# Optimization experiments

Measured on AMD Instinct MI355X. Metric: run time of the kernel, lower is better.

Reference implementation:

```python
"""Two-layer hybrid residual trunk for a streaming encoder (chunk-causal, CHUNK=64 frames).

Each layer: adaLN-modulated RMSNorm -> one combined input projection whose columns are
partitioned among three parallel head groups (RWKV-7 time mixing, chunked gated linear
attention, chunkwise retention) -> per-group transforms -> concatenation over head groups
-> one output projection -> gated residual add; then adaLN-modulated RMSNorm -> SwiGLU
FFN -> gated residual add. Final RMSNorm.

Inputs:  x (BATCH, SEQ, D_MODEL) float32, c (BATCH, D_MODEL) float32, per-layer parameters
         stacked along a leading DEPTH axis (value-residual parameters along DEPTH-1).
Output:  (BATCH, SEQ, D_MODEL).
"""
import jax, jax.numpy as jnp
from jax import lax
import numpy as np

D_MODEL = 1024
BATCH = 4
SEQ = 4096
DEPTH = 2

CHUNK = 64
EPS = 1e-6
HEAD_DV = 64
RWKV_WIDTH = D_MODEL // 2
RWKV_HEADS = RWKV_WIDTH // HEAD_DV
RWKV_N = HEAD_DV
RWKV_DECAY_LORA = 64
RWKV_AAA_LORA = 64
RWKV_MV_LORA = 32
RWKV_GATE_LORA = 128
RWKV_GN_EPS = 64e-5
GLA_WIDTH = D_MODEL // 4
GLA_HEADS = GLA_WIDTH // HEAD_DV
GLA_DK = HEAD_DV // 2
GLA_GATE_LORA = 16
GLA_GATE_TAU = 16.0
RET_WIDTH = D_MODEL - RWKV_WIDTH - GLA_WIDTH
RET_HEADS = RET_WIDTH // HEAD_DV
RET_DK = HEAD_DV // 2
ROPE_BASE = 10000.0
MIX_WIDTH = RWKV_WIDTH + GLA_WIDTH + RET_WIDTH
IN_SIZES = (RWKV_WIDTH, RWKV_WIDTH, RWKV_WIDTH,
            GLA_HEADS * GLA_DK, GLA_HEADS * GLA_DK, GLA_WIDTH, GLA_WIDTH,
            RET_HEADS * RET_DK, RET_HEADS * RET_DK, RET_WIDTH, RET_WIDTH)
D_IN = sum(IN_SIZES)
D_FF = -(-8 * D_MODEL // (3 * 256)) * 256


def _token_shift(x):
    return jnp.pad(x, ((0, 0), (1, 0), (0, 0)))[:, :-1, :]


def _rmsnorm(x, g):
    x32 = x.astype(jnp.float32)
    y = x32 * lax.rsqrt(jnp.mean(x32 * x32, axis=-1, keepdims=True) + EPS)
    return (y * g.astype(jnp.float32)).astype(x.dtype)


def _head_layernorm(y, eps):
    mu = jnp.mean(y, axis=-1, keepdims=True)
    yc = y - mu
    return yc * lax.rsqrt(jnp.mean(yc * yc, axis=-1, keepdims=True) + eps)


def _rope_tables(seq):
    half = RET_DK // 2
    inv_freq = ROPE_BASE ** (-jnp.arange(half, dtype=jnp.float32) / half)
    ang = jnp.arange(seq, dtype=jnp.float32)[:, None] * inv_freq[None, :]
    return jnp.cos(ang), jnp.sin(ang)


def _rope(x, cos, sin):
    half = x.shape[-1] // 2
    x1, x2 = x[..., :half], x[..., half:]
    c, s = cos[None, :, None, :], sin[None, :, None, :]
    return jnp.concatenate([x1 * c - x2 * s, x2 * c + x1 * s], axis=-1)


def _rwkv7_mixer(h, r, k, v, v_first, mu_rkv, mu_x, w0, w1, w2, a0, a1, a2,
                 g1, g2, k_k, k_a, r_k, ln_g, ln_b, vres):
    """RWKV-7 time mixing on the group's projected r, k, v. Returns (y [B,S,512], v)."""
    f32 = jnp.float32
    h = h.astype(f32)
    B, S, _ = h.shape
    H, N = RWKV_HEADS, RWKV_N
    dh = _token_shift(h) - h
    xw = h + dh * mu_x[0]
    xa = h + dh * mu_x[1]
    xg = h + dh * mu_x[2]
    r = r + (_token_shift(r) - r) * mu_rkv[0]
    k = k + (_token_shift(k) - k) * mu_rkv[1]
    v = v + (_token_shift(v) - v) * mu_rkv[2]
    w = -jax.nn.softplus(-(w0 + jnp.tanh(xw @ w1) @ w2)) - 0.5
    decay = jnp.exp(-jnp.exp(w))
    a = jax.nn.sigmoid(a0 + (xa @ a1) @ a2)
    g = jax.nn.sigmoid(xg @ g1) @ g2
    kk = (k * k_k).reshape(B, S, H, N)
    kk = kk / jnp.maximum(jnp.sqrt(jnp.sum(kk * kk, axis=-1, keepdims=True)), 1e-12)
    k = k * (1.0 + (a - 1.0) * k_a)
    if vres is not None:
        mu_v, v0, v1, v2 = vres
        xv = h + dh * mu_v
        v = v + (v_first - v) * jax.nn.sigmoid(v0 + (xv @ v1) @ v2)

    def to_tm(t):
        return jnp.moveaxis(t.reshape(B, S, H, N), 1, 0)

    xs = (to_tm(r), to_tm(decay), to_tm(k), to_tm(v), jnp.moveaxis(kk, 1, 0), to_tm(a))

    def step(state, inp):
        r_t, w_t, k_t, v_t, kk_t, a_t = inp
        s_kk = jnp.einsum('bhvk,bhk->bhv', state, kk_t)
        state = (state * w_t[:, :, None, :]
                 - s_kk[..., None] * (kk_t * a_t)[:, :, None, :]
                 + v_t[..., None] * k_t[:, :, None, :])
        return state, jnp.einsum('bhvk,bhk->bhv', state, r_t)

    _, y = lax.scan(step, jnp.zeros((B, H, N, N), f32), xs)
    y = jnp.moveaxis(y, 0, 1)
    y = _head_layernorm(y, RWKV_GN_EPS).reshape(B, S, H * N) * ln_g + ln_b
    rh, kh, vh = (t.reshape(B, S, H, N) for t in (r, k, v))
    bonus = jnp.sum(rh * kh * r_k, axis=-1, keepdims=True) * vh
    return (y + bonus.reshape(B, S, H * N)) * g, v


def _gla_mixer(h, q, k, v, gate, a1, a2, ab, ln_g):
    """Chunked gated linear attention, chunk-causal (full within own chunk). -> [B,S,256]."""
    f32 = jnp.float32
    h = h.astype(f32)
    B, S, _ = h.shape
    NC, H, DK, DV = S // CHUNK, GLA_HEADS, GLA_DK, HEAD_DV
    log_a = jax.nn.log_sigmoid((h @ a1) @ a2 + ab) / GLA_GATE_TAU

    def chunked(t, d):
        return t.reshape(B, NC, CHUNK, H, d).transpose(1, 0, 3, 2, 4)

    qc = chunked(q * DK ** -0.5, DK)
    kc = chunked(k, DK)
    vc = chunked(v, DV)
    bc = jnp.cumsum(chunked(log_a, DK), axis=3)
    b_end = bc[:, :, :, -1:, :]
    kv = jnp.einsum('nbhcd,nbhce->nbhde', kc * jnp.exp(b_end - bc), vc)

    def step(state, inp):
        kv_c, dec_c = inp
        return state * dec_c[..., None] + kv_c, state

    _, s_prev = lax.scan(step, jnp.zeros((B, H, DK, DV), f32), (kv, jnp.exp(b_end[:, :, :, 0, :])))
    inter = jnp.einsum('nbhcd,nbhde->nbhce', qc * jnp.exp(bc), s_prev)

    def intra(blk):
        q_, k_, v_, b_ = blk
        dec = jnp.exp(-jnp.abs(b_[:, :, :, None, :] - b_[:, :, None, :, :]))
        att = jnp.sum(q_[:, :, :, None, :] * k_[:, :, None, :, :] * dec, axis=-1)
        return jnp.einsum('bhnm,bhme->bhne', att, v_)

    o = inter + lax.map(intra, (qc, kc, vc, bc))
    o = o.transpose(1, 0, 3, 2, 4).reshape(B, S, H, DV)
    o = o * lax.rsqrt(jnp.mean(o * o, axis=-1, keepdims=True) + EPS) * ln_g
    return o.reshape(B, S, H * DV) * jax.nn.silu(gate)


def _retention_mixer(q, k, v, gate, cos, sin):
    """Multi-scale retention, chunkwise-recurrent form, chunk-causal. -> [B,S,256]."""
    f32 = jnp.float32
    B, S, _ = q.shape
    NC, H, DK, DV = S // CHUNK, RET_HEADS, RET_DK, HEAD_DV
    qh = _rope(q.reshape(B, S, H, DK), cos, sin) * DK ** -0.5
    kh = _rope(k.reshape(B, S, H, DK), cos, sin)
    log_gamma = jnp.log1p(-(2.0 ** (-5.0 - jnp.arange(H, dtype=f32))))
    pos = jnp.arange(CHUNK, dtype=f32)
    intra_dec = jnp.exp(log_gamma[:, None, None] * jnp.abs(pos[:, None] - pos[None, :]))
    k_dec = jnp.exp(log_gamma[None, :] * (CHUNK - 1.0 - pos)[:, None])
    q_dec = jnp.exp(log_gamma[None, :] * (pos + 1.0)[:, None])
    chunk_dec = jnp.exp(log_gamma * CHUNK)
    qc = qh.reshape(B, NC, CHUNK, H, DK)
    kc = kh.reshape(B, NC, CHUNK, H, DK)
    vc = v.reshape(B, NC, CHUNK, H, DV)
    scores = jnp.einsum('bnchd,bnmhd->bnhcm', qc, kc) * intra_dec
    intra = jnp.einsum('bnhcm,bnmhe->bnche', scores, vc)
    kv = jnp.einsum('bnmhd,bnmhe->nbhde', kc * k_dec[:, :, None], vc)

    def step(state, kv_c):
        return state * chunk_dec[:, None, None] + kv_c, state

    _, s_prev = lax.scan(step, jnp.zeros((B, H, DK, DV), f32), kv)
    inter = jnp.einsum('bnchd,nbhde->bnche', qc * q_dec[:, :, None], s_prev)
    o = _head_layernorm((intra + inter).reshape(B, S, H, DV), EPS)
    return o.reshape(B, S, H * DV) * jax.nn.silu(gate)


def setup_inputs(seed: int = 0) -> dict:
    key = jax.random.key(seed)
    ks = iter(jax.random.split(key, 48))
    f32 = jnp.float32

    def nrm(shape, scale):
        return jax.random.normal(next(ks), shape, f32) * scale

    def unif(shape, lo, hi):
        return jax.random.uniform(next(ks), shape, f32, lo, hi)

    L, D, RW = DEPTH, D_MODEL, RWKV_WIDTH
    return {
        'x': nrm((BATCH, SEQ, D), 1.0),
        'c': nrm((BATCH, D), 1.0),
        'ada_w': nrm((L, D, 6 * D), 0.02),
        'ada_b': nrm((L, 6 * D), 0.01),
        'norm1_g': 1.0 + nrm((L, D), 0.02),
        'norm2_g': 1.0 + nrm((L, D), 0.02),
        'w_in': nrm((L, D, D_IN), D ** -0.5),
        'w_out': nrm((L, MIX_WIDTH, D), MIX_WIDTH ** -0.5),
        'rk_mu_rkv': unif((L, 3, RW), 0.0, 1.0),
        'rk_mu_x': unif((L, 3, D), 0.0, 1.0),
        'rk_w0': unif((L, RW), -6.0, 1.0),
        'rk_w1': nrm((L, D, RWKV_DECAY_LORA), D ** -0.5),
        'rk_w2': nrm((L, RWKV_DECAY_LORA, RW), 0.1),
        'rk_a0': nrm((L, RW), 0.5),
        'rk_a1': nrm((L, D, RWKV_AAA_LORA), D ** -0.5),
        'rk_a2': nrm((L, RWKV_AAA_LORA, RW), 0.1),
        'rk_g1': nrm((L, D, RWKV_GATE_LORA), D ** -0.5),
        'rk_g2': nrm((L, RWKV_GATE_LORA, RW), RWKV_GATE_LORA ** -0.5),
        'rk_k_k': 0.85 + nrm((L, RW), 0.05),
        'rk_k_a': 1.0 + nrm((L, RW), 0.05),
        'rk_r_k': nrm((L, RWKV_HEADS, RWKV_N), 0.1),
        'rk_ln_g': 1.0 + nrm((L, RW), 0.02),
        'rk_ln_b': nrm((L, RW), 0.01),
        'rk_mu_v': unif((L - 1, D), 0.0, 1.0),
        'rk_v0': nrm((L - 1, RW), 0.5),
        'rk_v1': nrm((L - 1, D, RWKV_MV_LORA), D ** -0.5),
        'rk_v2': nrm((L - 1, RWKV_MV_LORA, RW), 0.1),
        'gla_a1': nrm((L, D, GLA_GATE_LORA), D ** -0.5),
        'gla_a2': nrm((L, GLA_GATE_LORA, GLA_HEADS * GLA_DK), GLA_GATE_LORA ** -0.5),
        'gla_ab': nrm((L, GLA_HEADS * GLA_DK), 0.1),
        'gla_ln_g': 1.0 + nrm((L, HEAD_DV), 0.02),
        'ffn_w_gate': nrm((L, D, D_FF), D ** -0.5),
        'ffn_w_up': nrm((L, D, D_FF), D ** -0.5),
        'ffn_w_down': nrm((L, D_FF, D), D_FF ** -0.5),
        'norm_f_g': 1.0 + nrm((D,), 0.02),
    }


def reference(x, c, ada_w, ada_b, norm1_g, norm2_g, w_in, w_out,
              rk_mu_rkv, rk_mu_x, rk_w0, rk_w1, rk_w2, rk_a0, rk_a1, rk_a2,
              rk_g1, rk_g2, rk_k_k, rk_k_a, rk_r_k, rk_ln_g, rk_ln_b,
              rk_mu_v, rk_v0, rk_v1, rk_v2,
              gla_a1, gla_a2, gla_ab, gla_ln_g,
              ffn_w_gate, ffn_w_up, ffn_w_down, norm_f_g):
    f32 = jnp.float32
    S = x.shape[1]
    cos, sin = _rope_tables(S)
    splits = np.cumsum(IN_SIZES)[:-1].tolist()
    cond = jax.nn.silu(c)
    v_first = None
    for l in range(DEPTH):
        mod = (cond @ ada_w[l] + ada_b[l])[:, None, :]
        sh1, sc1, gt1, sh2, sc2, gt2 = jnp.split(mod, 6, axis=-1)
        h = _rmsnorm(x, norm1_g[l]) * (1.0 + sc1) + sh1
        (rw_r, rw_k, rw_v, gl_q, gl_k, gl_v, gl_g,
         rt_q, rt_k, rt_v, rt_g) = jnp.split((h @ w_in[l]).astype(f32), splits, axis=-1)
        vres = None if l == 0 else (rk_mu_v[l - 1], rk_v0[l - 1], rk_v1[l - 1], rk_v2[l - 1])
        y_a, v_l = _rwkv7_mixer(h, rw_r, rw_k, rw_v, v_first, rk_mu_rkv[l], rk_mu_x[l],
                                rk_w0[l], rk_w1[l], rk_w2[l], rk_a0[l], rk_a1[l], rk_a2[l],
                                rk_g1[l], rk_g2[l], rk_k_k[l], rk_k_a[l], rk_r_k[l],
                                rk_ln_g[l], rk_ln_b[l], vres)
        if l == 0:
            v_first = v_l
        y_b = _gla_mixer(h, gl_q, gl_k, gl_v, gl_g, gla_a1[l], gla_a2[l], gla_ab[l], gla_ln_g[l])
        y_c = _retention_mixer(rt_q, rt_k, rt_v, rt_g, cos, sin)
        y = jnp.concatenate([y_a, y_b, y_c], axis=-1).astype(x.dtype) @ w_out[l]
        x = x + gt1 * y
        h = _rmsnorm(x, norm2_g[l]) * (1.0 + sc2) + sh2
        x = x + gt2 * ((jax.nn.silu(h @ ffn_w_gate[l]) * (h @ ffn_w_up[l])) @ ffn_w_down[l])
    return _rmsnorm(x, norm_f_g)
```

## Files before the change

kernel.hip:

```cpp
#include <hip/hip_runtime.h>
#include <hip/hip_cooperative_groups.h>
#include <cstdio>
#include <cstdint>
namespace cg = cooperative_groups;
#ifndef MK_MULTI
#define MK_MULTI 0
#endif
__device__ __forceinline__ int ltid() { int t = threadIdx.x; asm volatile("" : "+v"(t)); return t; }
__device__ __forceinline__ int lbid() { int b = blockIdx.x; asm volatile("" : "+s"(b)); return b; }
namespace pg8 {
#define PG8_LAS __attribute__((address_space(3)))
typedef unsigned short bf16_t;
typedef short bf16x8 __attribute__((ext_vector_type(8)));
typedef float f32x4 __attribute__((ext_vector_type(4)));
typedef unsigned u32x4 __attribute__((ext_vector_type(4)));
constexpr int BM = 256, BK = 64, HALF = 128, HTB = HALF * BK * 2  , STAGE_BYTES = 8 * HTB, NXCD = 8, WGM = 8;

__host__ __device__ __forceinline__ int lds_byte(int r, int c) { const int st = (r >> 4) * 2 + (c >> 5), rr = r & 15, cc = c & 31, ob = rr * 64 + cc * 2; return st * 1024 + (ob ^ (((ob >> 9) & 1) << 5)); }
__host__ __device__ __forceinline__ void stage_rc(int b, int& R, int& C) { const int st = b / 1024, sb = b % 1024, swz = sb ^ (((sb >> 9) & 1) << 5); R = (st >> 1) * 16 + swz / 64; C = (st & 1) * 32 + (swz % 64) / 2; }
__host__ __device__ __forceinline__ int perm32(int rho) { const int n = rho >> 4, i = rho & 15; return 8 * (i >> 2) + 4 * n + (i & 3); }

struct Unit { int pm, pn; };
struct Gemm { const bf16_t* A; const bf16_t* Bt; int M, N, K, lda; };

struct StaticOrder {
    int nM, nN, nwg, G, c;
    __host__ __device__ void init(int M, int N, int G_, int c_) { nM = M / BM; nN = N / BM; nwg = nM * nN; G = G_; c = c_; }
    __host__ __device__ bool next(int i, Unit& u) const {
        const long L = (long)i * G + c; if (L >= nwg) return false;
        int wgid = (int)L; { const int q = nwg / NXCD, r = nwg % NXCD, xcd = wgid % NXCD, off = wgid / NXCD; wgid = (xcd < r ? xcd * (q + 1) : r * (q + 1) + (xcd - r) * q) + off; }
        const int nig = WGM * nN, gid = wgid / nig, fm = gid * WGM, gsz = (nM - fm) < WGM ? (nM - fm) : WGM;
        u.pm = fm + ((wgid % nig) % gsz); u.pn = (wgid % nig) / gsz; return true;
    }
    __device__ __forceinline__ void a_ready(const Unit&) const {}
    __device__ __forceinline__ void done(const Unit&) const {}
};

__device__ __forceinline__ unsigned cvt_pk_bf16(float lo, float hi) { unsigned r; asm volatile("v_cvt_pk_bf16_f32 %0, %1, %2" : "=v"(r) : "v"(lo), "v"(hi)); return r; }
typedef float f32x2 __attribute__((ext_vector_type(2)));
__device__ __forceinline__ f32x2 gelu_pk(f32x2 v) {
    const f32x2 av = __builtin_elementwise_abs(v), d = av * 0.2316418882f + 1.0f;
    f32x2 t; t.x = __builtin_amdgcn_rcpf(d.x); t.y = __builtin_amdgcn_rcpf(d.y);
    f32x2 q = t * 0.5307027145f + (-0.7265760135f); q = q * t + 0.7107068705f; q = q * t + (-0.142248368f); q = q * t + 0.127414796f; q = q * t;
    const f32x2 s = (v * v) * (-0.72134752044f);
    f32x2 e; e.x = __builtin_amdgcn_exp2f(s.x); e.y = __builtin_amdgcn_exp2f(s.y);
    const f32x2 m = v * (q * e), r = v - m;
    f32x2 o; o.x = v.x < 0.f ? m.x : r.x; o.y = v.y < 0.f ? m.y : r.y; return o;
}

template <int ACT  > struct EpiBf16 {
    static constexpr bool PERM = true, AFTER_DRAIN = false; static_assert(ACT == 0 || ACT == 1, "EpiBf16: ACT is 0 (none) or 1 (gelu_pk)");
    bf16_t* O; int ldc; const float* bias; int split_cols; size_t split_stride; float scale0;
    __device__ __forceinline__ void operator()(const f32x4 (&acc)[2][2][4][2], const Unit& u, int wr, int wc, int fr, int fq) const {
        const int row0 = u.pm * BM + wr * 64 + fr; int colt = u.pn * BM; bf16_t* base = O;
        float sc = 1.f; if (split_cols) { const int t = colt / split_cols; base += (size_t)t * split_stride; colt -= t * split_cols; if (t == 0) sc = scale0; }
        const int col0 = colt + wc * 32 + 8 * fq, bcol0 = u.pn * BM + wc * 32 + 8 * fq;
        f32x4 bv[2][2];
#pragma unroll
        for (int bj = 0; bj < 2; ++bj)
#pragma unroll
            for (int n = 0; n < 2; ++n) bv[bj][n] = bias ? *(const f32x4*)(bias + bcol0 + bj * HALF + 4 * n) : (f32x4){0.f, 0.f, 0.f, 0.f};
#pragma unroll
        for (int ai = 0; ai < 2; ++ai)
#pragma unroll
            for (int m = 0; m < 4; ++m) { bf16_t* rowp = base + (size_t)(row0 + ai * HALF + m * 16) * ldc + col0;
#pragma unroll
                for (int bj = 0; bj < 2; ++bj) { f32x4 v0 = acc[ai][bj][m][0] + bv[bj][0], v1 = acc[ai][bj][m][1] + bv[bj][1];
                    if (ACT == 1) { f32x2 a = gelu_pk((f32x2){v0[0], v0[1]}), b = gelu_pk((f32x2){v0[2], v0[3]}), c = gelu_pk((f32x2){v1[0], v1[1]}), d = gelu_pk((f32x2){v1[2], v1[3]});
                        v0 = (f32x4){a.x, a.y, b.x, b.y}; v1 = (f32x4){c.x, c.y, d.x, d.y}; }
                    v0 = v0 * sc; v1 = v1 * sc; u32x4 w; w.x = cvt_pk_bf16(v0[0], v0[1]); w.y = cvt_pk_bf16(v0[2], v0[3]); w.z = cvt_pk_bf16(v1[0], v1[1]); w.w = cvt_pk_bf16(v1[2], v1[3]);
                    *(u32x4*)(rowp + bj * HALF) = w; } }
    }
};
template <class Epi, class Sched, bool ALIGN_EPI = false, bool SP2 = false>
__device__ __forceinline__ void gemm_phase(PG8_LAS unsigned char* lds, const Gemm g, const Sched& S, const Epi& E) {
    const int tid = ltid(), wid = __builtin_amdgcn_readfirstlane(tid >> 6), lane = tid & 63, wr = wid >> 2, wc = wid & 3, fr = lane & 15, fq = lane >> 4;
    const int K = g.K, nt = K / BK;
    unsigned voffA[2], voffB[2];
#pragma unroll
    for (int i = 0; i < 2; ++i) { int R, C; stage_rc(tid * 16 + i * 8192, R, C); const int Rb = Epi::PERM ? ((R & ~31) + perm32(R & 31)) : R;
        voffA[i] = (unsigned)(R * g.lda + C) * 2u; voffB[i] = (unsigned)(Rb * K + C) * 2u; }
    const size_t kstep = (size_t)(BK * 2);
    const size_t hstep = (size_t)HALF * K * 2;
    const size_t tstep = 2 * hstep; const size_t hstepA = (size_t)HALF * g.lda * 2, tstepA = 2 * hstepA;
    const unsigned ldsw = (unsigned)wid * 1024u;
    const int aoff = lds_byte(wr * 64 + fr, fq * 8), boff = lds_byte(wc * 32 + fr, fq * 8);
#define PG8_SA(b, h) (((b) * 2 + (h)) * HTB)
#define PG8_SB(b, h) ((4 + (b) * 2 + (h)) * HTB)
#define PG8_STAGE(bufoff, gbase, voff) do { _Pragma("unroll") for (int _i = 0; _i < 2; ++_i) \
        __builtin_amdgcn_global_load_lds((const unsigned*)((const char*)(gbase) + (voff)[_i]), (PG8_LAS unsigned*)(lds + (bufoff) + ldsw + _i * 8192), 16, 0, 0); } while (0)
#define PG8_LDA(dst, b, h) do { _Pragma("unroll") for (int m = 0; m < 4; ++m) _Pragma("unroll") for (int k = 0; k < 2; ++k) dst[m][k] = *(const PG8_LAS bf16x8*)(lds + PG8_SA(b, h) + aoff + m * 2048 + k * 1024); } while (0)
#define PG8_LDB(dst, b, h) do { _Pragma("unroll") for (int n = 0; n < 2; ++n) _Pragma("unroll") for (int k = 0; k < 2; ++k) dst[n][k] = *(const PG8_LAS bf16x8*)(lds + PG8_SB(b, h) + boff + n * 2048 + k * 1024); } while (0)
#define PG8_MMA(ai, bj, At, Bt) do { __builtin_amdgcn_s_setprio(1); _Pragma("unroll") for (int m = 0; m < 4; ++m) _Pragma("unroll") for (int n = 0; n < 2; ++n) _Pragma("unroll") for (int k = 0; k < 2; ++k) \
        acc[ai][bj][m][n] = __builtin_amdgcn_mfma_f32_16x16x32_bf16(Bt[n][k], At[m][k], acc[ai][bj][m][n], 0, 0, 0); __builtin_amdgcn_s_setprio(0); } while (0)
#define PG8_WAIT_V(n) asm volatile("s_waitcnt vmcnt(" #n ")" ::: "memory")
#define PG8_WAIT_L(n) asm volatile("s_waitcnt lgkmcnt(" #n ")" ::: "memory")
#define PG8_BAR __builtin_amdgcn_s_barrier()
#define PG8_SCHED __builtin_amdgcn_sched_barrier(0)
    Unit cur, nxt; int ui = 0;
    if (!S.next(0, cur)) return;
    f32x4 acc[2][2][4][2];
#pragma unroll
    for (int a = 0; a < 2; ++a)
#pragma unroll
        for (int b = 0; b < 2; ++b)
#pragma unroll
            for (int m = 0; m < 4; ++m)
#pragma unroll
                for (int n = 0; n < 2; ++n) acc[a][b][m][n] = (f32x4){0.f, 0.f, 0.f, 0.f};
    bf16x8 At[4][2], B0[2][2], B1[2][2];
    const char* cA = (const char*)g.A + (size_t)cur.pm * tstepA; const char* cB = (const char*)g.Bt + (size_t)cur.pn * tstep;
    S.a_ready(cur);
    if constexpr (SP2) {
        PG8_STAGE(PG8_SB(0, 0), cB, voffB); PG8_STAGE(PG8_SB(0, 1), cB + hstep, voffB); PG8_STAGE(PG8_SA(0, 0), cA, voffA); PG8_STAGE(PG8_SA(0, 1), cA + hstepA, voffA);
        if (wr == 1) PG8_BAR;
        PG8_WAIT_V(2); PG8_BAR;
        PG8_STAGE(PG8_SB(1, 0), cB + kstep, voffB); PG8_STAGE(PG8_SA(1, 0), cA + kstep, voffA); PG8_STAGE(PG8_SB(1, 1), cB + hstep + kstep, voffB);
        PG8_WAIT_V(6); PG8_BAR;
    } else {
        PG8_STAGE(PG8_SB(0, 0), cB, voffB); PG8_STAGE(PG8_SA(0, 0), cA, voffA); PG8_STAGE(PG8_SB(0, 1), cB + hstep, voffB); PG8_STAGE(PG8_SA(0, 1), cA + hstepA, voffA);
        if (wr == 1) PG8_BAR;
        PG8_WAIT_V(4); PG8_BAR;
        PG8_STAGE(PG8_SB(1, 0), cB + kstep, voffB); PG8_STAGE(PG8_SA(1, 0), cA + kstep, voffA); PG8_STAGE(PG8_SB(1, 1), cB + hstep + kstep, voffB);
        PG8_WAIT_V(6); PG8_BAR;
    }
    for (;;) {
        const bool has_next = S.next(ui + 1, nxt);
        const char* nA = has_next ? (const char*)g.A + (size_t)nxt.pm * tstepA : cA; const char* nB = has_next ? (const char*)g.Bt + (size_t)nxt.pn * tstep : cB;
        _Pragma("unroll 1") for (int t = 0; t < nt; t += 2) {
            const bool last = (t == nt - 2);
            const char* a1 = cA + (size_t)(t + 1) * kstep;
            const char* a2 = last ? nA : cA + (size_t)(t + 2) * kstep; const char* b2 = last ? nB : cB + (size_t)(t + 2) * kstep;
            const char* a3 = a2 + kstep; const char* b3 = b2 + kstep;
            if (last && has_next) S.a_ready(nxt);
            if constexpr (SP2) {
            PG8_LDB(B0, 0, 0); PG8_LDB(B1, 0, 1); PG8_SCHED; PG8_LDA(At, 0, 0); PG8_STAGE(PG8_SA(1, 1), a1 + hstepA, voffA);
            PG8_WAIT_V(8); PG8_WAIT_L(0); PG8_BAR; PG8_MMA(0, 0, At, B0); PG8_MMA(0, 1, At, B1); PG8_BAR; PG8_SCHED;
            PG8_LDA(At, 0, 1); PG8_STAGE(PG8_SB(0, 0), b2, voffB); PG8_STAGE(PG8_SB(0, 1), b2 + hstep, voffB); PG8_STAGE(PG8_SA(0, 0), a2, voffA);
            PG8_WAIT_V(8); PG8_WAIT_L(0); PG8_BAR; PG8_MMA(1, 0, At, B0); PG8_MMA(1, 1, At, B1); PG8_BAR; PG8_SCHED;
            PG8_LDB(B0, 1, 0); PG8_LDB(B1, 1, 1); PG8_SCHED; PG8_LDA(At, 1, 0); PG8_STAGE(PG8_SA(0, 1), a2 + hstepA, voffA);
            PG8_WAIT_V(8); PG8_WAIT_L(0); PG8_BAR; PG8_MMA(0, 0, At, B0); PG8_MMA(0, 1, At, B1); PG8_BAR; PG8_SCHED;
            PG8_LDA(At, 1, 1); PG8_STAGE(PG8_SB(1, 0), b3, voffB); PG8_STAGE(PG8_SB(1, 1), b3 + hstep, voffB); PG8_STAGE(PG8_SA(1, 0), a3, voffA);
            PG8_WAIT_V(8); PG8_WAIT_L(0); PG8_BAR; PG8_MMA(1, 0, At, B0); PG8_MMA(1, 1, At, B1); PG8_BAR; PG8_SCHED;
            } else {
            PG8_LDB(B0, 0, 0); PG8_SCHED; PG8_LDA(At, 0, 0); PG8_STAGE(PG8_SA(1, 1), a1 + hstepA, voffA);
            PG8_WAIT_L(8); PG8_BAR; PG8_WAIT_L(0); PG8_MMA(0, 0, At, B0); PG8_BAR; PG8_SCHED;
            PG8_LDB(B1, 0, 1); PG8_STAGE(PG8_SB(0, 0), b2, voffB);
            PG8_BAR; PG8_WAIT_L(0); PG8_MMA(0, 1, At, B1); PG8_BAR;
            PG8_LDA(At, 0, 1); PG8_STAGE(PG8_SA(0, 0), a2, voffA);
            PG8_BAR; PG8_WAIT_L(0); PG8_MMA(1, 0, At, B0); PG8_BAR; PG8_SCHED;
            PG8_STAGE(PG8_SB(0, 1), b2 + hstep, voffB);
            PG8_WAIT_V(6); PG8_BAR; PG8_MMA(1, 1, At, B1); PG8_BAR;
            PG8_LDB(B0, 1, 0); PG8_SCHED; PG8_LDA(At, 1, 0); PG8_STAGE(PG8_SA(0, 1), a2 + hstepA, voffA);
            PG8_WAIT_L(8); PG8_BAR; PG8_WAIT_L(0); PG8_MMA(0, 0, At, B0); PG8_BAR; PG8_SCHED;
            PG8_LDB(B1, 1, 1); PG8_STAGE(PG8_SB(1, 0), b3, voffB);
            PG8_BAR; PG8_WAIT_L(0); PG8_MMA(0, 1, At, B1); PG8_BAR;
            PG8_LDA(At, 1, 1); PG8_STAGE(PG8_SA(1, 0), a3, voffA);
            PG8_BAR; PG8_WAIT_L(0); PG8_MMA(1, 0, At, B0); PG8_BAR; PG8_SCHED;
            PG8_STAGE(PG8_SB(1, 1), b3 + hstep, voffB);
            PG8_WAIT_V(6); PG8_BAR; PG8_MMA(1, 1, At, B1); PG8_BAR;
            }
        }
        if constexpr (ALIGN_EPI) { if (wr == 0) PG8_BAR; }
        if constexpr (!Epi::AFTER_DRAIN) { E(acc, cur, wr, wc, fr, fq); S.done(cur); }
        if (!has_next) break;
#pragma unroll
        for (int a = 0; a < 2; ++a)
#pragma unroll
            for (int b = 0; b < 2; ++b)
#pragma unroll
                for (int m = 0; m < 4; ++m)
#pragma unroll
                    for (int n = 0; n < 2; ++n) acc[a][b][m][n] = (f32x4){0.f, 0.f, 0.f, 0.f};
        cur = nxt; cA = nA; cB = nB; ++ui;
        if constexpr (ALIGN_EPI) { if (wr == 1) PG8_BAR; }
    }
    PG8_WAIT_V(0);
    if constexpr (!ALIGN_EPI) { if (wr == 0) PG8_BAR; }
    PG8_BAR;
    if constexpr (Epi::AFTER_DRAIN) { E.fused(acc, cur, wr, wc, fr, fq, lds, wid, lane); S.done(cur); }
#undef PG8_SA
#undef PG8_SB
#undef PG8_STAGE
#undef PG8_LDA
#undef PG8_LDB
#undef PG8_MMA
#undef PG8_WAIT_V
#undef PG8_WAIT_L
#undef PG8_BAR
#undef PG8_SCHED
}
}

#define LAS __attribute__((address_space(3)))
typedef unsigned short bf16_t;
typedef float f32x4 __attribute__((ext_vector_type(4)));
typedef LAS float lfloat;

constexpr int NB = 4, SEQ = 4096, DM = 1024, MT = NB * SEQ, NL = 2;
constexpr int NIN = 3840, K2 = 384, N2 = 2304, DFF = 2816, NGU = 5632;
#ifndef EXTRA_SYNCS
#define EXTRA_SYNCS 0
#endif
#ifndef SCAN_TWICE
#define SCAN_TWICE 0
#endif
#ifndef XTRA_LDS
#define XTRA_LDS 0
#endif
#ifndef DUPMASK
#define DUPMASK 0
#endif
#ifndef PHMASK
#define PHMASK 0xfff
#endif
constexpr int NPH = 12;
constexpr size_t MiB = 1u << 20;
constexpr size_t OFF_MOD = 0, OFF_DEC = 1 * MiB, OFF_W = 2 * MiB;
constexpr size_t OFF_WIN = OFF_W, OFF_WO = OFF_WIN + (size_t)NIN * DM * 2, OFF_WGU = OFF_WO + (size_t)DM * DM * 2,
                 OFF_WD = OFF_WGU + (size_t)NGU * DM * 2, OFF_W2L = OFF_WD + (size_t)DM * DFF * 2, OFF_WEND = OFF_W2L + (size_t)N2 * K2 * 2;
constexpr size_t OFF_VF = 30 * MiB, OFF_XN = 46 * MiB, OFF_KV = OFF_XN, OFF_YS = OFF_XN + 16 * MiB;
constexpr size_t OFF_ZR = 78 * MiB, OFF_ZG = 126 * MiB, OFF_HFF = OFF_ZR, OFF_PRE = 174 * MiB, OFF_ZX = OFF_PRE, OFF_BND = 246 * MiB, OFF_BND0 = 249 * MiB, OFF_C12 = 250 * MiB, OFF_END = 251 * MiB;
static_assert(OFF_WEND <= OFF_VF, "weights fit");

struct Args { const float* in[35]; float* out; unsigned char* ws; int ph_lo, ph_hi, coop, pad; };
typedef const __attribute__((address_space(4))) Args CArgs;
__device__ __forceinline__ CArgs* launder_args(CArgs* p) { asm volatile("" : "+s"(p)); return p; }

__device__ __forceinline__ float bf2f(unsigned u16) { return __uint_as_float(u16 << 16); }
__device__ __forceinline__ f32x4 unpack4(uint2 u) { return (f32x4){__uint_as_float(u.x << 16), __uint_as_float(u.x & 0xffff0000u), __uint_as_float(u.y << 16), __uint_as_float(u.y & 0xffff0000u)}; }
typedef unsigned u32x2 __attribute__((ext_vector_type(2)));
__device__ __forceinline__ f32x4 unpack4(u32x2 u) { return (f32x4){__uint_as_float(u[0] << 16), __uint_as_float(u[0] & 0xffff0000u), __uint_as_float(u[1] << 16), __uint_as_float(u[1] & 0xffff0000u)}; }
__device__ __forceinline__ uint2 pack4(f32x4 v) { uint2 r; r.x = pg8::cvt_pk_bf16(v[0], v[1]); r.y = pg8::cvt_pk_bf16(v[2], v[3]); return r; }
__device__ __forceinline__ unsigned short f2bf1(float v) { return (unsigned short)(pg8::cvt_pk_bf16(v, 0.f) & 0xffffu); }
__device__ __forceinline__ float sigmoidf_(float x) { return __builtin_amdgcn_rcpf(1.f + __expf(-x)); }
__device__ __forceinline__ float siluf_(float x) { return x * sigmoidf_(x); }
__device__ __forceinline__ float tanhf_(float x) { return 1.f - 2.f * __builtin_amdgcn_rcpf(__expf(2.f * x) + 1.f); }
__device__ __forceinline__ float softplusf_(float z) { return fmaxf(z, 0.f) + __logf(1.f + __expf(-fabsf(z))); }
__device__ __forceinline__ float row_allreduce16(float v) {
    v += __int_as_float(__builtin_amdgcn_update_dpp(0, __float_as_int(v), 0x128, 0xf, 0xf, false));
    v += __int_as_float(__builtin_amdgcn_update_dpp(0, __float_as_int(v), 0x124, 0xf, 0xf, false));
    v += __int_as_float(__builtin_amdgcn_update_dpp(0, __float_as_int(v), 0x122, 0xf, 0xf, false));
    v += __int_as_float(__builtin_amdgcn_update_dpp(0, __float_as_int(v), 0x121, 0xf, 0xf, false));
    return v;
}
__device__ __forceinline__ float row_allreduce32(float v) {
    v = row_allreduce16(v);
    const auto rr = __builtin_amdgcn_permlane32_swap(__float_as_uint(v), __float_as_uint(v), false, false);
    return __uint_as_float(rr[0]) + __uint_as_float(rr[1]);
}
__device__ __forceinline__ float wave_sum(float v) {
#pragma unroll
    for (int o = 1; o < 64; o <<= 1) v += __shfl_xor(v, o);
    return v;
}
#define LDS_BARRIER() do { asm volatile("s_waitcnt lgkmcnt(0)" ::: "memory"); __builtin_amdgcn_s_barrier(); asm volatile("" ::: "memory"); } while (0)
__device__ __forceinline__ float sum4(f32x4 v) { return (v[0] + v[1]) + (v[2] + v[3]); }

namespace pg8 {
struct EpiIn {
    static constexpr bool PERM = true, AFTER_DRAIN = false;
    bf16_t *ZR, *ZG, *ZX;
    __device__ __forceinline__ void operator()(const f32x4 (&acc)[2][2][4][2], const Unit& u, int wr, int wc, int fr, int fq) const {
        int colt = u.pn * BM; bf16_t* base; int ldc;
        if (colt < 1536) { base = ZR; ldc = 1536; } else if (colt < 3072) { base = ZG; ldc = 1536; colt -= 1536; } else { base = ZX; ldc = 768; colt -= 3072; }
        const int row0 = u.pm * BM + wr * 64 + fr, col0 = colt + wc * 32 + 8 * fq;
#pragma unroll
        for (int ai = 0; ai < 2; ++ai)
#pragma unroll
            for (int m = 0; m < 4; ++m) { bf16_t* rowp = base + (size_t)(row0 + ai * HALF + m * 16) * ldc + col0;
#pragma unroll
                for (int bj = 0; bj < 2; ++bj) { const f32x4 v0 = acc[ai][bj][m][0], v1 = acc[ai][bj][m][1];
                    u32x4 w; w.x = cvt_pk_bf16(v0[0], v0[1]); w.y = cvt_pk_bf16(v0[2], v0[3]); w.z = cvt_pk_bf16(v1[0], v1[1]); w.w = cvt_pk_bf16(v1[2], v1[3]);
                    *(u32x4*)(rowp + bj * HALF) = w; } }
    }
};
struct EpiPlain {
    static constexpr bool PERM = true, AFTER_DRAIN = false;
    bf16_t* O; int ldc;
    __device__ __forceinline__ void operator()(const f32x4 (&acc)[2][2][4][2], const Unit& u, int wr, int wc, int fr, int fq) const {
        const int row0 = u.pm * BM + wr * 64 + fr, col0 = u.pn * BM + wc * 32 + 8 * fq;
#pragma unroll
        for (int ai = 0; ai < 2; ++ai)
#pragma unroll
            for (int m = 0; m < 4; ++m) { bf16_t* rowp = O + (size_t)(row0 + ai * HALF + m * 16) * ldc + col0;
#pragma unroll
                for (int bj = 0; bj < 2; ++bj) { const f32x4 v0 = acc[ai][bj][m][0], v1 = acc[ai][bj][m][1];
                    u32x4 w; w.x = cvt_pk_bf16(v0[0], v0[1]); w.y = cvt_pk_bf16(v0[2], v0[3]); w.z = cvt_pk_bf16(v1[0], v1[1]); w.w = cvt_pk_bf16(v1[2], v1[3]);
                    *(u32x4*)(rowp + bj * HALF) = w; } }
    }
};
struct EpiRes {
    static constexpr bool PERM = true, AFTER_DRAIN = false;
    const float* xin; float* xout; const float* gate;
    __device__ __forceinline__ void operator()(const f32x4 (&acc)[2][2][4][2], const Unit& u, int wr, int wc, int fr, int fq) const {
        const int b = u.pm >> 4; const float* gp = gate + b * 6144;
        const int row0 = u.pm * BM + wr * 64 + fr, col0 = u.pn * BM + wc * 32 + 8 * fq;
        f32x4 gv[2][2];
#pragma unroll
        for (int bj = 0; bj < 2; ++bj)
#pragma unroll
            for (int n = 0; n < 2; ++n) gv[bj][n] = *(const f32x4*)(gp + col0 + bj * HALF + 4 * n);
#pragma unroll
        for (int ai = 0; ai < 2; ++ai)
#pragma unroll
            for (int m = 0; m < 4; ++m) { const size_t off = (size_t)(row0 + ai * HALF + m * 16) * 1024 + col0;
#pragma unroll
                for (int bj = 0; bj < 2; ++bj)
#pragma unroll
                    for (int n = 0; n < 2; ++n) { const f32x4 xi = *(const f32x4*)(xin + off + bj * HALF + 4 * n);
                        *(f32x4*)(xout + off + bj * HALF + 4 * n) = xi + gv[bj][n] * acc[ai][bj][m][n]; } }
    }
};
struct EpiSwiGLU {
    static constexpr bool PERM = true, AFTER_DRAIN = false;
    bf16_t* H;
    __device__ __forceinline__ void operator()(const f32x4 (&acc)[2][2][4][2], const Unit& u, int wr, int wc, int fr, int fq) const {
        const int row0 = u.pm * BM + wr * 64 + fr, col0 = u.pn * HALF + wc * 32 + 8 * fq;
#pragma unroll
        for (int ai = 0; ai < 2; ++ai)
#pragma unroll
            for (int m = 0; m < 4; ++m) { bf16_t* rowp = H + (size_t)(row0 + ai * HALF + m * 16) * DFF + col0;
                f32x4 g0 = acc[ai][0][m][0], g1 = acc[ai][0][m][1]; const f32x4 u0 = acc[ai][1][m][0], u1 = acc[ai][1][m][1];
#pragma unroll
                for (int i = 0; i < 4; ++i) { g0[i] = siluf_(g0[i]) * u0[i]; g1[i] = siluf_(g1[i]) * u1[i]; }
                u32x4 w; w.x = cvt_pk_bf16(g0[0], g0[1]); w.y = cvt_pk_bf16(g0[2], g0[3]); w.z = cvt_pk_bf16(g1[0], g1[1]); w.w = cvt_pk_bf16(g1[2], g1[3]);
                *(u32x4*)rowp = w; }
    }
};
}

template <class F> __device__ __forceinline__ void prep_mat(bf16_t* dst, int NR, int K, int gtid, int gthreads, F src) {
    const int total = NR * (K >> 3);
    for (int i = gtid; i < total; i += gthreads) { const int n = i % NR, kb = i / NR; float v[8];
#pragma unroll
        for (int j = 0; j < 8; ++j) v[j] = src(n, kb * 8 + j);
        uint4 o; o.x = pg8::cvt_pk_bf16(v[0], v[1]); o.y = pg8::cvt_pk_bf16(v[2], v[3]); o.z = pg8::cvt_pk_bf16(v[4], v[5]); o.w = pg8::cvt_pk_bf16(v[6], v[7]);
        *(uint4*)(dst + (size_t)n * K + kb * 8) = o; }
}
template <class F, class R> __device__ __forceinline__ void prep_mat_rm(bf16_t* dst, int NR, int K, int gtid, int gthreads, F src, R rowmap) {
    const int total = NR * (K >> 3);
    for (int i = gtid; i < total; i += gthreads) { const int n = i % NR, kb = i / NR; float v[8];
#pragma unroll
        for (int j = 0; j < 8; ++j) v[j] = src(n, kb * 8 + j);
        uint4 o; o.x = pg8::cvt_pk_bf16(v[0], v[1]); o.y = pg8::cvt_pk_bf16(v[2], v[3]); o.z = pg8::cvt_pk_bf16(v[4], v[5]); o.w = pg8::cvt_pk_bf16(v[6], v[7]);
        *(uint4*)(dst + (size_t)rowmap(n) * K + kb * 8) = o; }
}
__device__ __forceinline__ void transpose_item(const float* W  , int ldw, bf16_t* WT  , int K, lfloat* scr, int lane) {
#pragma unroll 8
    for (int i = 0; i < 32; ++i) { const int kk = 2 * i + (lane >> 5); scr[kk * 33 + (lane & 31)] = W[(size_t)kk * ldw + (lane & 31)]; }
    asm volatile("s_waitcnt lgkmcnt(0)" ::: "memory");
    const int c = lane & 7;
#pragma unroll
    for (int jj = 0; jj < 4; ++jj) { const int n = (lane >> 3) + 8 * jj; const lfloat* p = scr + (8 * c) * 33 + n;
        uint4 o; o.x = pg8::cvt_pk_bf16(p[0], p[33]); o.y = pg8::cvt_pk_bf16(p[66], p[99]); o.z = pg8::cvt_pk_bf16(p[132], p[165]); o.w = pg8::cvt_pk_bf16(p[198], p[231]);
        *(uint4*)(WT + (size_t)n * K + 8 * c) = o; }
    asm volatile("s_waitcnt lgkmcnt(0)" ::: "memory");
}
__device__ __forceinline__ void phase_weights_tiled(CArgs* ap, int l, lfloat* lds) {
    const int tid = ltid(), lane = tid & 63, wave = tid >> 6; lfloat* scr = lds + wave * 2176;
    const int gw = lbid() * 8 + wave, ngw = gridDim.x * 8; unsigned char* ws = ap->ws;
    constexpr int I_IN = 16 * 96, I_O = 16 * 32, I_G = 16 * 88, I_D = 44 * 32, NIT = I_IN + I_O + 2 * I_G + I_D;
    for (int it = gw; it < NIT; it += ngw) { CArgs& a = *launder_args(ap); int r = it;
        if (r < I_IN) { const int kb = r / 96, nb = r % 96; transpose_item(a.in[6] + (size_t)l * DM * 3072 + (size_t)(kb * 64) * 3072 + nb * 32, 3072, (bf16_t*)(ws + OFF_WIN) + (size_t)(nb * 32) * DM + kb * 64, DM, scr, lane); continue; } r -= I_IN;
        if (r < I_O) { const int kb = r / 32, nb = r % 32; const int ks = (kb * 64 + 512) & 1023;
            transpose_item(a.in[7] + (size_t)l * DM * DM + (size_t)ks * DM + nb * 32, DM, (bf16_t*)(ws + OFF_WO) + (size_t)(nb * 32) * DM + kb * 64, DM, scr, lane); continue; } r -= I_O;
        if (r < 2 * I_G) { const int up = r >= I_G; if (up) r -= I_G; const int kb = r / 88, nb = r % 88, n0 = nb * 32; const int row0 = (n0 >> 7) * 256 + (n0 & 127) + (up ? 128 : 0);
            const float* W = (up ? a.in[32] : a.in[31]) + (size_t)l * DM * DFF;
            transpose_item(W + (size_t)(kb * 64) * DFF + n0, DFF, (bf16_t*)(ws + OFF_WGU) + (size_t)row0 * DM + kb * 64, DM, scr, lane); continue; } r -= 2 * I_G;
        { const int kb = r / 32, nb = r % 32; transpose_item(a.in[33] + (size_t)l * DFF * DM + (size_t)(kb * 64) * DM + nb * 32, DM, (bf16_t*)(ws + OFF_WD) + (size_t)(nb * 32) * DFF + kb * 64, DFF, scr, lane); }
    }
}
__device__ __forceinline__ void phase_weights(CArgs* ap, int l) {
    const int gtid = lbid() * 512 + ltid(), gth = gridDim.x * 512;
    unsigned char* ws = ap->ws;
    {   CArgs& a = *launder_args(ap);
        const float* mux = a.in[9] + (size_t)l * 3 * DM; const float* w1 = a.in[11] + (size_t)l * DM * 64; const float* a1 = a.in[14] + (size_t)l * DM * 64;
        const float* g1 = a.in[16] + (size_t)l * DM * 128; const float* muv = a.in[23]; const float* v1 = a.in[25]; const float* ga1 = a.in[27] + (size_t)l * DM * 16;
        prep_mat((bf16_t*)(ws + OFF_WIN) + (size_t)3072 * DM, 768, DM, gtid, gth, [=](int n, int k) -> float {
            if (n < 128) { const float mu = mux[k]; const int j = n & 63; return (n < 64 ? 1.f - mu : mu) * w1[k * 64 + j]; }
            if (n < 256) { const float mu = mux[DM + k]; const int j = n & 63; return (n < 192 ? 1.f - mu : mu) * a1[k * 64 + j]; }
            if (n < 512) { const float mu = mux[2 * DM + k]; const int j = n & 127; return (n < 384 ? 1.f - mu : mu) * g1[k * 128 + j]; }
            if (n < 576) { if (l == 0) return 0.f; const float mu = muv[k]; const int j = n & 31; return (n < 544 ? 1.f - mu : mu) * v1[k * 32 + j]; }
            if (n < 592) return ga1[k * 16 + (n - 576)];
            return 0.f; });
    }
    {   CArgs& a = *launder_args(ap);
        const float* w2 = a.in[12] + (size_t)l * 64 * 512; const float* a2 = a.in[15] + (size_t)l * 64 * 512; const float* g2 = a.in[17] + (size_t)l * 128 * 512;
        const float* v2 = a.in[26]; const float* ga2 = a.in[28] + (size_t)l * 16 * 128;
        prep_mat((bf16_t*)(ws + OFF_W2L), N2, K2, gtid, gth, [=](int n, int k) -> float {
            if (n < 512) return k < 64 ? w2[k * 512 + n] : 0.f;
            if (n < 1024) return (k >= 64 && k < 128) ? a2[(k - 64) * 512 + (n - 512)] : 0.f;
            if (n < 1536) return (k >= 128 && k < 256) ? g2[(k - 128) * 512 + (n - 1024)] : 0.f;
            if (n < 2048) return (l == 1 && k >= 256 && k < 288) ? v2[(k - 256) * 512 + (n - 1536)] : 0.f;
            if (n < 2176) return (k >= 288 && k < 304) ? ga2[(k - 288) * 128 + (n - 2048)] : 0.f;
            return 0.f; });
    }
}
__device__ __forceinline__ void phase_adaln(CArgs& a, lfloat* lds) {
    const int tid = ltid(); lfloat* sc = lds; lfloat* part = lds + 4096;
    for (int i = tid; i < 4096; i += 512) sc[i] = siluf_(a.in[1][i]);
    __syncthreads();
    float* mod = (float*)(a.ws + OFF_MOD);
    for (int item = lbid(); item < 2 * 192; item += gridDim.x) {
        const int l = item / 192, col0 = (item % 192) * 32, col = tid & 31, kg = tid >> 5;
        const float* W = a.in[2] + (size_t)l * DM * 6144 + col0 + col;
        float acc0 = 0.f, acc1 = 0.f, acc2 = 0.f, acc3 = 0.f;
#pragma unroll 8
        for (int kk = 0; kk < 64; ++kk) { const int k = kg * 64 + kk; const float w = W[(size_t)k * 6144];
            acc0 += sc[k] * w; acc1 += sc[1024 + k] * w; acc2 += sc[2048 + k] * w; acc3 += sc[3072 + k] * w; }
        part[(kg * 4 + 0) * 32 + col] = acc0; part[(kg * 4 + 1) * 32 + col] = acc1; part[(kg * 4 + 2) * 32 + col] = acc2; part[(kg * 4 + 3) * 32 + col] = acc3;
        __syncthreads();
        if (tid < 128) { const int b = tid >> 5; float s = a.in[3][l * 6144 + col0 + col];
#pragma unroll
            for (int g = 0; g < 16; ++g) s += part[(g * 4 + b) * 32 + col];
            mod[(l * 4 + b) * 6144 + col0 + col] = s; }
        __syncthreads();
    }
}
__device__ __forceinline__ void phase_modnorm(const float* X, const float* g, const float* mod  , int sh_off, bf16_t* out) {
    const int lane = ltid() & 63, gw = lbid() * 8 + (ltid() >> 6), ngw = gridDim.x * 8;
    for (int m = gw; m < MT; m += ngw) {
        const f32x4* xr = (const f32x4*)(X + (size_t)m * DM) + lane; f32x4 v[4]; float s = 0.f;
#pragma unroll
        for (int j = 0; j < 4; ++j) { v[j] = xr[64 * j]; s += sum4(v[j] * v[j]); }
        const float rstd = rsqrtf(wave_sum(s) * (1.f / DM) + 1e-6f);
        const float* mp = mod + (m >> 12) * 6144 + sh_off;
        uint2* o = (uint2*)(out + (size_t)m * DM) + lane;
#pragma unroll
        for (int j = 0; j < 4; ++j) { const int c = 4 * lane + 256 * j; const f32x4 gg = *(const f32x4*)(g + c), sh = *(const f32x4*)(mp + c), sc = *(const f32x4*)(mp + 1024 + c);
            o[64 * j] = pack4(v[j] * rstd * gg * (1.f + sc) + sh); }
    }
}
__device__ __forceinline__ void phase_finalnorm(float* X, const float* g) {
    const int lane = ltid() & 63, gw = lbid() * 8 + (ltid() >> 6), ngw = gridDim.x * 8;
    for (int m = gw; m < MT; m += ngw) {
        f32x4* xr = (f32x4*)(X + (size_t)m * DM) + lane; f32x4 v[4]; float s = 0.f;
#pragma unroll
        for (int j = 0; j < 4; ++j) { v[j] = xr[64 * j]; s += sum4(v[j] * v[j]); }
        const float rstd = rsqrtf(wave_sum(s) * (1.f / DM) + 1e-6f);
#pragma unroll
        for (int j = 0; j < 4; ++j) { const int c = 4 * lane + 256 * j; xr[64 * j] = v[j] * rstd * *(const f32x4*)(g + c); }
    }
}
__device__ __forceinline__ void load8(const bf16_t* p, float (&v)[8]) { const uint4 u = *(const uint4*)p;
    v[0] = __uint_as_float(u.x << 16); v[1] = __uint_as_float(u.x & 0xffff0000u); v[2] = __uint_as_float(u.y << 16); v[3] = __uint_as_float(u.y & 0xffff0000u);
    v[4] = __uint_as_float(u.z << 16); v[5] = __uint_as_float(u.z & 0xffff0000u); v[6] = __uint_as_float(u.w << 16); v[7] = __uint_as_float(u.w & 0xffff0000u); }
__device__ __forceinline__ void store8(bf16_t* p, const float (&v)[8]) { uint4 o; o.x = pg8::cvt_pk_bf16(v[0], v[1]); o.y = pg8::cvt_pk_bf16(v[2], v[3]); o.z = pg8::cvt_pk_bf16(v[4], v[5]); o.w = pg8::cvt_pk_bf16(v[6], v[7]); *(uint4*)p = o; }
__device__ __forceinline__ void phase_loramid(const bf16_t* ZX, bf16_t* A2, const bf16_t* ZR, bf16_t* BND, bf16_t* BND0) {
    const int gtid = lbid() * 512 + ltid(), gth = gridDim.x * 512;
    for (int i = gtid; i < 1024 * 192; i += gth) { const int row = i / 192, q8 = (i % 192) * 8;
        *(uint4*)(BND + (size_t)row * 1536 + q8) = *(const uint4*)(ZR + (size_t)(row * 16 + 15) * 1536 + q8); }
    for (int i = gtid; i < 1024 * 64; i += gth) { const int row = i / 64, q8 = (i % 64) * 8;
        *(uint4*)(BND0 + (size_t)row * 512 + q8) = *(const uint4*)(ZR + (size_t)(row * 16) * 1536 + 512 + q8); }
    for (int i = gtid; i < MT * 48; i += gth) { const int m = i / 48, cg = i % 48, c = cg * 8, t = m & (SEQ - 1);
        const bf16_t* zr = ZX + (size_t)m * 768; float p[8], q[8], o[8];
        int pc, qc, mode;
        if (c < 64) { pc = c; qc = 64 + c; mode = 0; } else if (c < 128) { pc = 128 + (c - 64); qc = 192 + (c - 64); mode = 1; }
        else if (c < 256) { pc = 256 + (c - 128); qc = 384 + (c - 128); mode = 2; } else if (c < 288) { pc = 512 + (c - 256); qc = 544 + (c - 256); mode = 1; }
        else if (c < 304) { pc = 576 + (c - 288); qc = 0; mode = 3; } else { pc = 0; qc = 0; mode = 4; }
        if (mode == 4) {
#pragma unroll
            for (int j = 0; j < 8; ++j) o[j] = 0.f;
        } else {
            load8(zr + pc, p);
            if (mode != 3 && t > 0) load8(zr - 768 + qc, q); else {
#pragma unroll
                for (int j = 0; j < 8; ++j) q[j] = 0.f; }
#pragma unroll
            for (int j = 0; j < 8; ++j) { const float s = p[j] + q[j]; o[j] = mode == 0 ? tanhf_(s) : (mode == 2 ? sigmoidf_(s) : s); }
        }
        store8(A2 + (size_t)m * K2 + c, o); }
}
struct RwConst { f32x4 mu_r, mu_k, mu_v, k_k, k_a, w0, a0, v0; };
__device__ __forceinline__ RwConst rw_load_const(CArgs& a, int l, int c) {
    RwConst k; const float* mu = a.in[8] + (size_t)l * 3 * 512;
    k.mu_r = *(const f32x4*)(mu + c); k.mu_k = *(const f32x4*)(mu + 512 + c); k.mu_v = *(const f32x4*)(mu + 1024 + c);
    k.k_k = *(const f32x4*)(a.in[18] + l * 512 + c); k.k_a = *(const f32x4*)(a.in[19] + l * 512 + c);
    k.w0 = *(const f32x4*)(a.in[10] + l * 512 + c); k.a0 = *(const f32x4*)(a.in[13] + l * 512 + c);
    k.v0 = l ? *(const f32x4*)(a.in[24] + c) : (f32x4){0.f, 0.f, 0.f, 0.f};
    return k;
}
struct RwTok { uint2 r, k, v, wpre, apre, vgpre, vf; };
__device__ __forceinline__ RwTok rw_load_tok(const bf16_t* ZR, const bf16_t* PRE, const bf16_t* VF, int l, int m, int c) {
    RwTok x; const uint2 z = {0u, 0u};
    const uint2* zr = (const uint2*)(ZR + (size_t)m * 1536 + c); x.r = zr[0]; x.k = zr[128]; x.v = zr[256];
    const uint2* pr = (const uint2*)(PRE + (size_t)m * N2 + c); x.wpre = pr[0]; x.apre = pr[128];
    if (l) { x.vgpre = pr[384]; x.vf = *(const uint2*)(VF + (size_t)m * 512 + c); } else { x.vgpre = z; x.vf = z; }
    return x;
}
__device__ __forceinline__ void phase_rwkv_prep(CArgs& a, int l) {
    bf16_t* ZR = (bf16_t*)(a.ws + OFF_ZR); bf16_t* PRE = (bf16_t*)(a.ws + OFF_PRE); bf16_t* VF = (bf16_t*)(a.ws + OFF_VF); const bf16_t* BND = (const bf16_t*)(a.ws + OFF_BND);
    const bf16_t* BND0 = (const bf16_t*)(a.ws + OFF_BND0); float2* C12 = (float2*)(a.ws + OFF_C12);
    const int g16 = (lbid() * 512 + ltid()) >> 4, ng16 = gridDim.x * 32, j = ltid() & 15;
    for (int g = g16; g < 8192; g += ng16) { const int hd = g & 7, run = g >> 3, c = hd * 64 + 4 * j, mbeg = run * 16;
        const RwConst k = rw_load_const(a, l, c);
        uint2 rp = {0u, 0u}, kp = rp, vp = rp;
        if (mbeg & (SEQ - 1)) { const uint2* bp = (const uint2*)(BND + (size_t)(run - 1) * 1536 + c); rp = bp[0]; kp = bp[128]; vp = bp[256]; }
        const bool has_next = ((mbeg + 16) & (SEQ - 1)) != 0;
        uint2 knext = {0u, 0u}; if (has_next) knext = *(const uint2*)(BND0 + (size_t)(run + 1) * 512 + c);
        RwTok cur = rw_load_tok(ZR, PRE, VF, l, mbeg, c);
        f32x4 dprev = {0.f, 0.f, 0.f, 0.f}, kxprev = dprev, bprev = dprev;
        for (int i = 0; i <= 16; ++i) { const int m = mbeg + i;
            RwTok nxt = cur; if (i < 15) nxt = rw_load_tok(ZR, PRE, VF, l, m + 1, c);
            if (i == 16) { cur.k = knext; }
            f32x4 kq = unpack4(cur.k); kq = kq + (unpack4(kp) - kq) * k.mu_k;
            const f32x4 kkv = kq * k.k_k; const float ss = row_allreduce16(sum4(kkv * kkv));
            const float inv = 1.f / fmaxf(sqrtf(ss), 1e-12f);
            f32x4 kk = kkv * inv; if (i == 16 && !has_next) kk = (f32x4){0.f, 0.f, 0.f, 0.f};
            if (i > 0) {
                const float c1 = row_allreduce16(sum4(kxprev * kk)), c2 = row_allreduce16(sum4(bprev * kk));
                *(uint2*)(PRE + (size_t)(m - 1) * N2 + 512 + c) = pack4(dprev * kk);
                if (j == 0) C12[(size_t)(m - 1) * 8 + hd] = make_float2(c1, c2);
            }
            if (i < 16) {
                f32x4 r = unpack4(cur.r), v = unpack4(cur.v);
                r = r + (unpack4(rp) - r) * k.mu_r; v = v + (unpack4(vp) - v) * k.mu_v;
                const f32x4 apre = k.a0 + unpack4(cur.apre), wv = k.w0 + unpack4(cur.wpre); f32x4 av, lw;
#pragma unroll
                for (int q = 0; q < 4; ++q) { av[q] = sigmoidf_(apre[q]); lw[q] = -__expf(-softplusf_(-wv[q]) - 0.5f); }
                const f32x4 kx = kq * (1.f + (av - 1.f) * k.k_a);
                if (l) { const f32x4 vg = k.v0 + unpack4(cur.vgpre), vf = unpack4(cur.vf);
#pragma unroll
                    for (int q = 0; q < 4; ++q) v[q] = v[q] + (vf[q] - v[q]) * sigmoidf_(vg[q]); }
                uint2* zr = (uint2*)(ZR + (size_t)m * 1536 + c); uint2* pr = (uint2*)(PRE + (size_t)m * N2 + c);
                const uint2 lwp = pack4(lw), kxp = pack4(kx), bp4 = pack4(kk * av);
                zr[0] = pack4(r); zr[128] = kxp; const uint2 vpk = pack4(v); zr[256] = vpk;
                pr[0] = lwp; pr[384] = bp4;
                if (l == 0) *(uint2*)(VF + (size_t)m * 512 + c) = vpk;
                const f32x4 lwr = unpack4(lwp); dprev = (f32x4){__expf(lwr[0]), __expf(lwr[1]), __expf(lwr[2]), __expf(lwr[3])}; kxprev = unpack4(kxp); bprev = unpack4(bp4);
                rp = cur.r; kp = cur.k; vp = cur.v; cur = nxt; }
        }
    }
}
constexpr int GL_BC = 0, GL_QA = 2048, GL_QB = GL_QA + 2112, GL_QC = GL_QB + 2112, GL_KA = GL_QC + 2112, GL_KB = GL_KA + 2112, GL_KT = GL_KB + 2112,
              GL_V = GL_KT + 2112, GL_SP = GL_V + 4096, GL_ATT = GL_SP + 2048, GL_END = GL_ATT + 64 * 65;
static_assert(GL_END * 4 <= 131072, "GLA/RET LDS");
__device__ __forceinline__ float ret_log2gamma(int h) { return __log2f(1.f - exp2f(-5.f - (float)h)); }
__device__ __forceinline__ void glaret_setup(CArgs& a, int l, int type, int b, int h, int c, lfloat* lds) {
    const int tid = ltid(); const int m0 = b * SEQ + c * 64;
    const bf16_t* ZG = (const bf16_t*)(a.ws + OFF_ZG); const bf16_t* PRE = (const bf16_t*)(a.ws + OFF_PRE);
    lfloat* bc = lds + GL_BC;
    if (type == 0) {
        { const int t = tid >> 3, d4 = (tid & 7) * 4; const f32x4 x = unpack4(*(const uint2*)(PRE + (size_t)(m0 + t) * N2 + 2048 + h * 32 + d4)) + *(const f32x4*)(a.in[29] + l * 128 + h * 32 + d4);
#pragma unroll
          for (int i = 0; i < 4; ++i) bc[t * 32 + d4 + i] = -softplusf_(-x[i]) * (1.f / 16.f); }
        __syncthreads();
        {
            lfloat* seg = lds + GL_ATT; const int d = tid & 31, sg = tid >> 5;
            float v0 = bc[(sg * 4 + 0) * 32 + d], v1 = v0 + bc[(sg * 4 + 1) * 32 + d], v2 = v1 + bc[(sg * 4 + 2) * 32 + d], v3 = v2 + bc[(sg * 4 + 3) * 32 + d];
            seg[sg * 32 + d] = v3;
            __syncthreads();
            float off = 0.f;
#pragma unroll
            for (int q = 0; q < 15; ++q) off += (q < sg) ? seg[q * 32 + d] : 0.f;
            bc[(sg * 4 + 0) * 32 + d] = v0 + off; bc[(sg * 4 + 1) * 32 + d] = v1 + off; bc[(sg * 4 + 2) * 32 + d] = v2 + off; bc[(sg * 4 + 3) * 32 + d] = v3 + off;
        }
        __syncthreads();
    }
    const float scl = 0.17677669529663687f;
    {
        const int t = tid >> 3, i0 = (tid & 7) * 2; const int qoff = type ? 768 : 0, koff = type ? 896 : 128;
        const bf16_t* zr = ZG + (size_t)(m0 + t) * 1536 + h * 32 + i0;
        const unsigned q1u = *(const unsigned*)(zr + qoff), q2u = *(const unsigned*)(zr + qoff + 16), k1u = *(const unsigned*)(zr + koff), k2u = *(const unsigned*)(zr + koff + 16);
        const float l2g = ret_log2gamma(h);
#pragma unroll
        for (int u = 0; u < 2; ++u) { const int i = i0 + u;
            const float q1 = u ? __uint_as_float(q1u & 0xffff0000u) : __uint_as_float(q1u << 16), q2 = u ? __uint_as_float(q2u & 0xffff0000u) : __uint_as_float(q2u << 16);
            const float k1 = u ? __uint_as_float(k1u & 0xffff0000u) : __uint_as_float(k1u << 16), k2 = u ? __uint_as_float(k2u & 0xffff0000u) : __uint_as_float(k2u << 16);
            const int o1 = t * 33 + i, o2 = t * 33 + i + 16;
            if (type == 0) {
                const float b1 = bc[t * 32 + i], b2 = bc[t * 32 + i + 16], e1 = bc[63 * 32 + i], e2 = bc[63 * 32 + i + 16];
                const float p1 = __expf(b1), m1 = __expf(-b1), p2 = __expf(b2), m2 = __expf(-b2);
                lds[GL_QA + o1] = q1 * scl * p1; lds[GL_QB + o1] = q1 * scl * m1; lds[GL_QC + o1] = q1 * scl * p1; lds[GL_KA + o1] = k1 * m1; lds[GL_KB + o1] = k1 * p1; lds[GL_KT + o1] = k1 * __expf(e1 - b1);
                lds[GL_QA + o2] = q2 * scl * p2; lds[GL_QB + o2] = q2 * scl * m2; lds[GL_QC + o2] = q2 * scl * p2; lds[GL_KA + o2] = k2 * m2; lds[GL_KB + o2] = k2 * p2; lds[GL_KT + o2] = k2 * __expf(e2 - b2);
            } else {
                const float invf = exp2f(-(float)i * 0.8304820237218406f);
                const float ang = (float)(c * 64 + t) * invf; const float nr = rintf(ang * 0.15915494309189535f);
                float rr = fmaf(-nr, 6.28125f, ang); rr = fmaf(-nr, 1.9353071795864769e-3f, rr);
                const float cs = __cosf(rr), sn = __sinf(rr);
                const float qr1 = q1 * cs - q2 * sn, qr2 = q2 * cs + q1 * sn, kr1 = k1 * cs - k2 * sn, kr2 = k2 * cs + k1 * sn;
                const float gq = exp2f(l2g * (float)(t + 1)), gk = exp2f(l2g * (float)(63 - t));
                lds[GL_QA + o1] = qr1 * scl; lds[GL_QB + o1] = qr1 * scl; lds[GL_QC + o1] = qr1 * scl * gq; lds[GL_KA + o1] = kr1; lds[GL_KB + o1] = kr1; lds[GL_KT + o1] = kr1 * gk;
                lds[GL_QA + o2] = qr2 * scl; lds[GL_QB + o2] = qr2 * scl; lds[GL_QC + o2] = qr2 * scl * gq; lds[GL_KA + o2] = kr2; lds[GL_KB + o2] = kr2; lds[GL_KT + o2] = kr2 * gk;
            } }
    }
    {
        const int t = tid >> 3, e8 = (tid & 7) * 8; float v[8]; load8(ZG + (size_t)(m0 + t) * 1536 + (type ? 1024 : 256) + h * 64 + e8, v);
#pragma unroll
        for (int i = 0; i < 8; ++i) lds[GL_V + t * 64 + e8 + i] = v[i];
    }
    __syncthreads();
}
__device__ __forceinline__ void phase_glaret_kv(CArgs& a, int l, lfloat* lds) {
    const int tid = ltid(); float* KV = (float*)(a.ws + OFF_KV); float* DEC = (float*)(a.ws + OFF_DEC);
    for (int uid = lbid(); uid < 2048; uid += gridDim.x) {
        const int type = uid >> 10, bh = (uid >> 6) & 15, c = uid & 63, b = bh >> 2, h = bh & 3;
        glaret_setup(a, l, type, b, h, c, lds);
        const int d = tid >> 4, e4 = (tid & 15) * 4; f32x4 acc = {0.f, 0.f, 0.f, 0.f};
#pragma unroll 8
        for (int t = 0; t < 64; ++t) acc += lds[GL_KT + t * 33 + d] * *(const LAS f32x4*)(lds + GL_V + t * 64 + e4);
        *(f32x4*)(KV + ((size_t)((type * 16 + bh) * 64 + c)) * 2048 + d * 64 + e4) = acc;
        if (type == 0 && tid < 32) DEC[(bh * 64 + c) * 32 + tid] = __expf(lds[GL_BC + 63 * 32 + tid]);
        __syncthreads();
    }
}
__device__ __forceinline__ void phase_glaret_out(CArgs& a, int l, lfloat* lds) {
    const int tid = ltid(); const float* KV = (const float*)(a.ws + OFF_KV);
    const bf16_t* ZG = (const bf16_t*)(a.ws + OFF_ZG); bf16_t* PRE = (bf16_t*)(a.ws + OFF_PRE);
    for (int uid = lbid(); uid < 2048; uid += gridDim.x) {
        const int type = uid >> 10, bh = (uid >> 6) & 15, c = uid & 63, b = bh >> 2, h = bh & 3; const int m0 = b * SEQ + c * 64;
        { const f32x4 s = *(const f32x4*)(KV + ((size_t)((type * 16 + bh) * 64 + c)) * 2048 + tid * 4); *(LAS f32x4*)(lds + GL_SP + tid * 4) = s; }
        glaret_setup(a, l, type, b, h, c, lds);
        const int n = tid >> 3, g8 = (tid & 7) * 8;
        {
            float acc[8];
#pragma unroll
            for (int i = 0; i < 8; ++i) acc[i] = 0.f;
            for (int d = 0; d < 32; ++d) { const float qa = lds[GL_QA + n * 33 + d], qb = lds[GL_QB + n * 33 + d];
#pragma unroll
                for (int i = 0; i < 8; ++i) { const int m = g8 + i; acc[i] += (m <= n) ? qa * lds[GL_KA + m * 33 + d] : qb * lds[GL_KB + m * 33 + d]; } }
            const float l2g = ret_log2gamma(h);
#pragma unroll
            for (int i = 0; i < 8; ++i) { const int m = g8 + i; const float pm = type ? exp2f(l2g * (float)(m > n ? m - n : n - m)) : 1.f; lds[GL_ATT + n * 65 + m] = acc[i] * pm; }
        }
        __syncthreads();
        f32x4 o0 = {0.f, 0.f, 0.f, 0.f}, o1 = {0.f, 0.f, 0.f, 0.f};
#pragma unroll 4
        for (int m = 0; m < 64; ++m) { const float w = lds[GL_ATT + n * 65 + m]; o0 += w * *(const LAS f32x4*)(lds + GL_V + m * 64 + g8); o1 += w * *(const LAS f32x4*)(lds + GL_V + m * 64 + g8 + 4); }
#pragma unroll 4
        for (int d = 0; d < 32; ++d) { const float w = lds[GL_QC + n * 33 + d]; o0 += w * *(const LAS f32x4*)(lds + GL_SP + d * 64 + g8); o1 += w * *(const LAS f32x4*)(lds + GL_SP + d * 64 + g8 + 4); }
        float s1 = sum4(o0) + sum4(o1); s1 += __shfl_xor(s1, 1); s1 += __shfl_xor(s1, 2); s1 += __shfl_xor(s1, 4);
        const float mean = type ? s1 * (1.f / 64.f) : 0.f;
        o0 = o0 - mean; o1 = o1 - mean;
        float s2 = sum4(o0 * o0) + sum4(o1 * o1); s2 += __shfl_xor(s2, 1); s2 += __shfl_xor(s2, 2); s2 += __shfl_xor(s2, 4);
        const float rs = rsqrtf(s2 * (1.f / 64.f) + 1e-6f);
        o0 = o0 * rs; o1 = o1 * rs;
        if (type == 0) { const float* lg = a.in[30] + l * 64 + g8; o0 = o0 * *(const f32x4*)lg; o1 = o1 * *(const f32x4*)(lg + 4); }
        float gt[8]; load8(ZG + (size_t)(m0 + n) * 1536 + (type ? 1280 : 512) + h * 64 + g8, gt);
        float ov[8];
#pragma unroll
        for (int i = 0; i < 4; ++i) { ov[i] = o0[i] * siluf_(gt[i]); ov[4 + i] = o1[i] * siluf_(gt[4 + i]); }
        store8(PRE + (size_t)(m0 + n) * N2 + type * 256 + h * 64 + g8, ov);
        __syncthreads();
    }
}
__device__ __forceinline__ void phase_rwkv_out(CArgs& a, int l) {
    const bf16_t* ZR = (const bf16_t*)(a.ws + OFF_ZR); bf16_t* PRE = (bf16_t*)(a.ws + OFF_PRE); const bf16_t* YS = (const bf16_t*)(a.ws + OFF_YS);
    const int g16 = (lbid() * 512 + ltid()) >> 4, ng16 = gridDim.x * 32, j = ltid() & 15;
    for (int it = g16; it < MT * 8; it += ng16) { const int m = it >> 3, hd = it & 7, c = hd * 64 + 4 * j;
        const uint2* zr = (const uint2*)(ZR + (size_t)m * 1536 + c);
        const f32x4 r = unpack4(zr[0]), kx = unpack4(zr[128]), v = unpack4(zr[256]);
        const f32x4 g4 = unpack4(*(const uint2*)(PRE + (size_t)m * N2 + 1024 + c));
        const f32x4 y4 = unpack4(*(const uint2*)(YS + (size_t)m * 512 + c));
        const f32x4 rk = *(const f32x4*)(a.in[20] + l * 512 + c);
        const float bonus = row_allreduce16(sum4(r * kx * rk));
        const float mean = row_allreduce16(sum4(y4)) * (1.f / 64.f); const f32x4 yc = y4 - mean;
        const float var = row_allreduce16(sum4(yc * yc)) * (1.f / 64.f); const float rs = rsqrtf(var + 64e-5f);
        const f32x4 lg = *(const f32x4*)(a.in[21] + l * 512 + c), lb = *(const f32x4*)(a.in[22] + l * 512 + c);
        const f32x4 res = (yc * rs * lg + lb + bonus * v) * g4;
        *(uint2*)(PRE + (size_t)m * N2 + 512 + c) = pack4(res);
    }
}
__device__ __forceinline__ void phase_scan(CArgs& a, int l, lfloat* lds, bool do_chunks) {
    const int tid = ltid(), bid = lbid();
    {
        const int gid = bid * 512 + tid;
        if (do_chunks && gid < 65536) { const int type = gid >> 15, r = gid & 32767, bh = r >> 11, elem = r & 2047, d = elem >> 6, h = bh & 3;
            float* base = (float*)(a.ws + OFF_KV) + ((size_t)((type * 16 + bh) * 64)) * 2048 + elem; const float* dec = (const float*)(a.ws + OFF_DEC) + (size_t)(bh * 64) * 32 + d;
            const float rdec = exp2f(ret_log2gamma(h) * 64.f); float s = 0.f;
            for (int c0 = 0; c0 < 64; c0 += 8) { float kv[8], dc[8];
#pragma unroll
                for (int u = 0; u < 8; ++u) { kv[u] = base[(size_t)(c0 + u) * 2048]; dc[u] = type ? rdec : dec[(c0 + u) * 32]; }
#pragma unroll
                for (int u = 0; u < 8; ++u) { base[(size_t)(c0 + u) * 2048] = s; s = s * dc[u] + kv[u]; } }
        }
    }
    const int bh = bid & 31, rg = bid >> 5, b = bh >> 3, hd = bh & 7, wave = tid >> 6, lane = tid & 63;
    const int m0 = b * SEQ;
    const bf16_t* ZR = (const bf16_t*)(a.ws + OFF_ZR); const bf16_t* PRE = (const bf16_t*)(a.ws + OFF_PRE); bf16_t* YS = (bf16_t*)(a.ws + OFF_YS);
    constexpr int TB = 32, NBLK = SEQ / TB, REC = 28, STEP = 16 * REC, BUF = TB * STEP, PBUF = TB * 64, POFF = 2 * BUF;
    static_assert((2 * BUF + 2 * PBUF) * 4 <= 131072, "scan LDS");
    const bool stager = wave >= 4, scanner = wave < 2; const int st = tid - 256, j = st & 15, c = hd * 64 + 4 * j, tok0 = st >> 4;
    const float2* C12 = (const float2*)(a.ws + OFF_C12);
    struct StRaw { u32x2 r, kx, v, lw, kk, b, cc; };
    StRaw ra, rb, sa, sb;
#define ST_LOAD(dst, m) do { const bf16_t* zr_ = ZR + (size_t)(m) * 1536 + c; const bf16_t* pr_ = PRE + (size_t)(m) * N2 + c; \
        asm volatile("global_load_dwordx2 %0, %1, off" : "=v"(dst.r) : "v"(zr_) : "memory"); \
        asm volatile("global_load_dwordx2 %0, %1, off offset:1024" : "=v"(dst.kx) : "v"(zr_) : "memory"); \
        asm volatile("global_load_dwordx2 %0, %1, off offset:2048" : "=v"(dst.v) : "v"(zr_) : "memory"); \
        asm volatile("global_load_dwordx2 %0, %1, off" : "=v"(dst.lw) : "v"(pr_) : "memory"); \
        asm volatile("global_load_dwordx2 %0, %1, off offset:1024" : "=v"(dst.kk) : "v"(pr_) : "memory"); \
        asm volatile("global_load_dwordx2 %0, %1, off offset:3072" : "=v"(dst.b) : "v"(pr_) : "memory"); \
        { const float2* cp_ = C12 + (size_t)(m) * 8 + hd; asm volatile("global_load_dwordx2 %0, %1, off" : "=v"(dst.cc) : "v"(cp_) : "memory"); } } while (0)
#define ST_PIN(dst) asm volatile("" : "+v"(dst.r), "+v"(dst.kx), "+v"(dst.v), "+v"(dst.lw), "+v"(dst.kk), "+v"(dst.b), "+v"(dst.cc))
#define ST_PUT(src, tok, blk) do { lfloat* q_ = lds + ((blk) & 1) * BUF + (tok) * STEP + j * REC; f32x4 w_ = unpack4(src.lw); \
        w_[0] = __expf(w_[0]); w_[1] = __expf(w_[1]); w_[2] = __expf(w_[2]); w_[3] = __expf(w_[3]); \
        *(LAS f32x4*)(q_) = w_; *(LAS f32x4*)(q_ + 4) = unpack4(src.kk); *(LAS f32x4*)(q_ + 8) = unpack4(src.b); *(LAS f32x4*)(q_ + 12) = unpack4(src.kx); \
        *(LAS f32x4*)(q_ + 16) = unpack4(src.r); *(LAS f32x4*)(q_ + 20) = unpack4(src.v); *(LAS u32x2*)(q_ + 24) = src.cc; } while (0)
#define ST_REDUCE(blk) do { const int tt_ = st >> 3, w_ = (st >> 2) & 1, rl_ = st & 3; \
        const LAS unsigned short* p_ = (const LAS unsigned short*)(lds + POFF + ((blk) & 1) * PBUF) + tt_ * 128 + w_ * 64 + rl_ * 16; \
        const pg8::u32x4 a0_ = *(const LAS pg8::u32x4*)p_, a1_ = *(const LAS pg8::u32x4*)(p_ + 8); \
        float s_ = ((bf2f(a0_[0] & 0xffffu) + bf2f(a0_[0] >> 16)) + (bf2f(a0_[1] & 0xffffu) + bf2f(a0_[1] >> 16))) + ((bf2f(a0_[2] & 0xffffu) + bf2f(a0_[2] >> 16)) + (bf2f(a0_[3] & 0xffffu) + bf2f(a0_[3] >> 16))); \
        s_ += ((bf2f(a1_[0] & 0xffffu) + bf2f(a1_[0] >> 16)) + (bf2f(a1_[1] & 0xffffu) + bf2f(a1_[1] >> 16))) + ((bf2f(a1_[2] & 0xffffu) + bf2f(a1_[2] >> 16)) + (bf2f(a1_[3] & 0xffffu) + bf2f(a1_[3] >> 16))); \
        YS[(size_t)(m0 + (blk) * TB + tt_) * 512 + hd * 64 + rg * 8 + w_ * 4 + rl_] = f2bf1(s_); } while (0)
    if (stager) { ST_LOAD(ra, m0 + tok0); ST_LOAD(rb, m0 + tok0 + 16); asm volatile("s_waitcnt vmcnt(0)" ::: "memory"); ST_PIN(ra); ST_PIN(rb); ST_PUT(ra, tok0, 0); ST_PUT(rb, tok0 + 16, 0);
        ST_LOAD(ra, m0 + TB + tok0); ST_LOAD(rb, m0 + TB + tok0 + 16); ST_LOAD(sa, m0 + 2 * TB + tok0); ST_LOAD(sb, m0 + 2 * TB + tok0 + 16); }
    LDS_BARRIER();
    typedef float f32x2s __attribute__((ext_vector_type(2)));
    f32x4 S = {0.f, 0.f, 0.f, 0.f}; float dk = 0.f;
    const int q = lane & 15, vrow = rg * 8 + (wave & 1) * 4 + (lane >> 4);
#define SCAN_BODY(i, XA, XB) do { \
        if (stager) { \
            if ((i) + 1 < NBLK) { if ((i) + 2 < NBLK) asm volatile("s_waitcnt vmcnt(14)" ::: "memory"); else asm volatile("s_waitcnt vmcnt(0)" ::: "memory"); ST_PIN(XA); ST_PIN(XB); ST_PUT(XA, tok0, (i) + 1); ST_PUT(XB, tok0 + 16, (i) + 1); }     \
            if ((i) > 0) ST_REDUCE((i) - 1); \
            if ((i) + 3 < NBLK) { const int t3_ = m0 + ((i) + 3) * TB + tok0; ST_LOAD(XA, t3_); ST_LOAD(XB, t3_ + 16); } \
        } else if (scanner) { \
            const lfloat* buf = lds + ((i) & 1) * BUF + q * REC; const lfloat* vb = lds + ((i) & 1) * BUF + (vrow >> 2) * REC + 20 + (vrow & 3); \
            LAS unsigned short* pp = (LAS unsigned short*)(lds + POFF + ((i) & 1) * PBUF) + (wave & 1) * 64 + lane; \
            f32x4 XW[3], XK[3], XB_[3], XX[3], XR[3]; float VV[3]; f32x2s XC[3]; \
            _Pragma("unroll") for (int t_ = 0; t_ < 2; ++t_) { const lfloat* p = buf + t_ * STEP; XW[t_] = *(const LAS f32x4*)p; XK[t_] = *(const LAS f32x4*)(p + 4); XB_[t_] = *(const LAS f32x4*)(p + 8); XX[t_] = *(const LAS f32x4*)(p + 12); XR[t_] = *(const LAS f32x4*)(p + 16); XC[t_] = *(const LAS f32x2s*)(p + 24); VV[t_] = vb[t_ * STEP]; } \
            _Pragma("unroll") for (int tt = 0; tt < TB; ++tt) { \
                if (tt + 2 < TB) { const lfloat* p = buf + (tt + 2) * STEP; const int s_ = (tt + 2) % 3; XW[s_] = *(const LAS f32x4*)p; XK[s_] = *(const LAS f32x4*)(p + 4); XB_[s_] = *(const LAS f32x4*)(p + 8); XX[s_] = *(const LAS f32x4*)(p + 12); XR[s_] = *(const LAS f32x4*)(p + 16); XC[s_] = *(const LAS f32x2s*)(p + 24); VV[s_] = vb[(tt + 2) * STEP]; } \
                const f32x4 w = XW[tt % 3], kk = XK[tt % 3], bb = XB_[tt % 3], kx = XX[tt % 3], r = XR[tt % 3]; const float vv = VV[tt % 3]; \
                if (XTRA_LDS) { f32x4 d0_ = *(const LAS f32x4*)(buf + tt * STEP + 4), d1_ = *(const LAS f32x4*)(buf + tt * STEP + 8); asm volatile("" :: "v"(d0_), "v"(d1_)); } \
                const f32x2s cc = XC[tt % 3]; const float A_ = row_allreduce16(sum4(S * kk));     \
                const float pre_ = vv * cc[0] - dk * cc[1]; \
                S = S * w + (vv * kx - dk * bb); \
                pp[tt * 128] = (unsigned short)(__float_as_uint(sum4(S * r)) >> 16); dk = A_ + pre_; }     \
        } \
        LDS_BARRIER(); } while (0)
    for (int i = 0; i < NBLK; i += 2) { SCAN_BODY(i, ra, rb); SCAN_BODY(i + 1, sa, sb); }
    if (stager) ST_REDUCE(NBLK - 1);
    asm volatile("s_waitcnt vmcnt(0)" ::: "memory");
#undef SCAN_BODY
#undef ST_REDUCE
#undef ST_LOAD
#undef ST_PIN
#undef ST_PUT
}
#define GAS __attribute__((address_space(1)))
constexpr size_t OFF_BAR = 512 * 1024, BAR_BYTES = 16384;
#define XB_TMO      128
#define XB_XCNT(j)  (256  + 64 * (j))
#define XB_XSUB(j)  (1280 + 64 * (j))
#define XB_XGEN(j)  (2304 + 64 * (j))
#define XB_TOP      3328
#define XB_TOPGEN   3392
#define XCD_BAR_WORDS 3456
#define XB_SPIN_CAP (1u << 18)

__device__ __forceinline__ unsigned xb_ld(unsigned* p)              { return __hip_atomic_load(p, __ATOMIC_RELAXED, __HIP_MEMORY_SCOPE_AGENT); }
__device__ __forceinline__ unsigned xb_add(unsigned* p, unsigned v) { return __hip_atomic_fetch_add(p, v, __ATOMIC_RELAXED, __HIP_MEMORY_SCOPE_AGENT); }
__device__ __forceinline__ unsigned xb_xcc_id() { return (unsigned)__builtin_amdgcn_s_getreg((3 << 11) | 20) & 0xFu; }
#define XB_SPIN(cond, bar) do { unsigned _sp = 0; while (cond) { __builtin_amdgcn_s_sleep(1); \
    if ((++_sp & 255u) == 0u) { if (xb_ld(&(bar)[XB_TMO])) break; if (_sp > XB_SPIN_CAP) { atomicAdd(&(bar)[XB_TMO], 1u); break; } } } } while (0)

struct XcdBarrier {
    unsigned* bar; unsigned x;
    volatile LAS unsigned* st;
};

__device__ __forceinline__ XcdBarrier xcd_barrier_post(unsigned* bar, volatile LAS unsigned* st) {
    XcdBarrier b; b.bar = bar; b.x = xb_xcc_id(); b.st = st;
    if (threadIdx.x == 0) (void)xb_add(&bar[XB_XCNT(b.x)], 1u);
    return b;
}
__device__ __forceinline__ void xcd_barrier_complete(unsigned* bar, unsigned x, unsigned& nloc, unsigned& nx) {
    const unsigned G = gridDim.x * gridDim.y * gridDim.z;
    unsigned sum, cnt, mine, sp = 0u;
    for (;;) {
        sum = 0u; cnt = 0u; mine = 0u;
#pragma unroll
        for (unsigned j = 0; j < 16; ++j) { const unsigned c = xb_ld(&bar[XB_XCNT(j)]); sum += c; cnt += (c > 0u) ? 1u : 0u; mine = (j == x) ? c : mine; }
        if (sum == G) break;
        __builtin_amdgcn_s_sleep(1);
        if ((++sp & 255u) == 0u) { if (xb_ld(&bar[XB_TMO])) break; if (sp > XB_SPIN_CAP) { atomicAdd(&bar[XB_TMO], 1u); break; } }
    }
    nloc = mine > 0u ? mine : 1u; nx = cnt > 0u ? cnt : 1u;
}

__device__ __forceinline__ void xcd_barrier(const XcdBarrier& b) {
    asm volatile("s_waitcnt vmcnt(0)" ::: "memory");
    __syncthreads();
    if (threadIdx.x == 0) {
        unsigned* bar = b.bar;
        __builtin_amdgcn_s_waitcnt(0);
        unsigned nloc = b.st[0], nx = b.st[1];
        if (nloc == 0u) { xcd_barrier_complete(bar, b.x, nloc, nx); b.st[0] = nloc; b.st[1] = nx; }
        const unsigned old = xb_add(&bar[XB_XSUB(b.x)], 1u);
        const unsigned gen = old / nloc;
        if (old + 1u == (gen + 1u) * nloc) {
            __builtin_amdgcn_fence(__ATOMIC_RELEASE, "agent");
            asm volatile("s_waitcnt vmcnt(0)" ::: "memory");
            const unsigned og = xb_add(&bar[XB_TOP], 1u);
            const unsigned tg = og / nx;
            if (og + 1u == (tg + 1u) * nx) xb_add(&bar[XB_TOPGEN], 1u);
            else XB_SPIN(xb_ld(&bar[XB_TOPGEN]) == tg, bar);
            __builtin_amdgcn_fence(__ATOMIC_ACQUIRE, "agent");
            xb_add(&bar[XB_XGEN(b.x)], 1u);
            asm volatile("s_waitcnt vmcnt(0)" ::: "memory");
        } else {
            XB_SPIN(xb_ld(&bar[XB_XGEN(b.x)]) == gen, bar);
            __builtin_amdgcn_fence(__ATOMIC_ACQUIRE, "agent");
            asm volatile("s_waitcnt vmcnt(0)" ::: "memory");
        }
    }
    __syncthreads();
}

__global__ void __launch_bounds__(512, 2) mega_fwd(Args a_unused) {
    CArgs* ap0 = (CArgs*)__builtin_amdgcn_kernarg_segment_ptr();
    extern __shared__ __attribute__((aligned(16))) unsigned char lds_raw[];
    LAS unsigned char* ldsb = (LAS unsigned char*)lds_raw; lfloat* ldsf = (lfloat*)lds_raw;
    cg::grid_group grid = cg::this_grid();
    const int ph_lo = ap0->ph_lo, ph_hi = ap0->ph_hi, coop = ap0->coop;
    volatile LAS unsigned* MISC = (volatile LAS unsigned*)(ldsb + 131072);
    if (threadIdx.x < 16) MISC[threadIdx.x] = 0u;
    __syncthreads();
    const XcdBarrier xbar = xcd_barrier_post((unsigned*)(ap0->ws + OFF_BAR), MISC + 8);
    for (int ph = ph_lo; ph < ph_hi; ++ph) {
        const int l = ph / NPH, k = ph % NPH;
        const int nrep = (ph < NL * NPH && ((DUPMASK >> k) & 1)) ? 2 : 1;
        for (int rep = 0; rep < nrep; ++rep) {
        if (rep) { if (coop == 2) grid.sync(); else if (coop) xcd_barrier(xbar); }
        CArgs* ap = launder_args(ap0); CArgs& a = *ap;
        unsigned char* ws = a.ws; const int G = gridDim.x, bx = lbid();
        float* MOD = (float*)(ws + OFF_MOD);
        bf16_t* XN = (bf16_t*)(ws + OFF_XN); bf16_t* ZR = (bf16_t*)(ws + OFF_ZR); bf16_t* ZG = (bf16_t*)(ws + OFF_ZG); bf16_t* ZX = (bf16_t*)(ws + OFF_ZX);
        bf16_t* PRE = (bf16_t*)(ws + OFF_PRE); bf16_t* HFF = (bf16_t*)(ws + OFF_HFF);
        const float* mod = MOD + l * 4 * 6144;
        if (ph == NL * NPH) { phase_finalnorm(a.out, a.in[34]); }
        else if (k == 0 && (PHMASK & 1)) { if (l == 0) phase_adaln(a, ldsf); phase_weights(ap, l); __syncthreads(); phase_weights_tiled(ap, l, ldsf); }
        else if (k == 1 && (PHMASK >> 1 & 1)) { phase_modnorm(l == 0 ? a.in[0] : a.out, a.in[4] + l * DM, mod, 0, XN); }
        else if (k == 2 && (PHMASK >> 2 & 1)) { pg8::Gemm g{XN, (const bf16_t*)(ws + OFF_WIN), MT, NIN, DM, DM}; pg8::StaticOrder S; S.init(MT, NIN, G, bx); pg8::EpiIn E{ZR, ZG, ZX};
            pg8::gemm_phase<pg8::EpiIn, pg8::StaticOrder, true, true>(ldsb, g, S, E); }
        else if (k == 3 && (PHMASK >> 3 & 1)) { phase_loramid(ZX, XN, ZR, (bf16_t*)(ws + OFF_BND), (bf16_t*)(ws + OFF_BND0)); }
        else if (k == 4 && (PHMASK >> 4 & 1)) { pg8::Gemm g{XN, (const bf16_t*)(ws + OFF_W2L), MT, N2, K2, K2}; pg8::StaticOrder S; S.init(MT, N2, G, bx); pg8::EpiPlain E{PRE, N2};
            pg8::gemm_phase<pg8::EpiPlain, pg8::StaticOrder, true, true>(ldsb, g, S, E); }
        else if (k == 5 && (PHMASK >> 5 & 1)) { phase_rwkv_prep(a, l); phase_glaret_kv(a, l, ldsf); }
        else if (k == 6 && (PHMASK >> 6 & 1)) { phase_scan(a, l, ldsf, rep == 0); }
        else if (k == 7 && (PHMASK >> 7 & 1)) { phase_rwkv_out(a, l); phase_glaret_out(a, l, ldsf); }
        else if (k == 8 && (PHMASK >> 8 & 1)) { pg8::Gemm g{PRE, (const bf16_t*)(ws + OFF_WO), MT, DM, DM, N2}; pg8::StaticOrder S; S.init(MT, DM, G, bx); pg8::EpiRes E{l == 0 ? a.in[0] : a.out, a.out, mod + 2048};
            pg8::gemm_phase<pg8::EpiRes, pg8::StaticOrder, true, true>(ldsb, g, S, E); }
        else if (k == 9 && (PHMASK >> 9 & 1)) { phase_modnorm(a.out, a.in[5] + l * DM, mod, 3072, XN); }
        else if (k == 10 && (PHMASK >> 10 & 1)) { pg8::Gemm g{XN, (const bf16_t*)(ws + OFF_WGU), MT, NGU, DM, DM}; pg8::StaticOrder S; S.init(MT, NGU, G, bx); pg8::EpiSwiGLU E{HFF};
            pg8::gemm_phase<pg8::EpiSwiGLU, pg8::StaticOrder, true, true>(ldsb, g, S, E); }
        else if (PHMASK >> 11 & 1) { pg8::Gemm g{HFF, (const bf16_t*)(ws + OFF_WD), MT, DM, DFF, DFF}; pg8::StaticOrder S; S.init(MT, DM, G, bx); pg8::EpiRes E{a.out, a.out, mod + 5120};
            pg8::gemm_phase<pg8::EpiRes, pg8::StaticOrder, true, true>(ldsb, g, S, E); }
        }
        if (ph + 1 < ph_hi) { if (coop == 2) grid.sync(); else if (coop) { xcd_barrier(xbar); for (int xs = 0; xs < EXTRA_SYNCS; ++xs) xcd_barrier(xbar); } }
    }
}

constexpr int LDS_BYTES = 147456;
extern "C" void kernel_launch(void* const* d_in, const int* in_sizes, int n_in, void* d_out, int out_size, void* d_ws, size_t ws_size, hipStream_t stream) {
    static int grid = 0;
    if (grid == 0) {
        if (n_in != 35 || out_size != MT * DM || ws_size < OFF_END) { fprintf(stderr, "kernel_launch: unexpected problem (n_in %d out %d ws %zu)\n", n_in, out_size, ws_size); grid = -1; return; }
        int dev = 0, cus = 0, per_cu = 0;
        hipGetDevice(&dev); hipDeviceGetAttribute(&cus, hipDeviceAttributeMultiprocessorCount, dev);
        hipFuncSetAttribute((const void*)mega_fwd, hipFuncAttributeMaxDynamicSharedMemorySize, LDS_BYTES);
        hipOccupancyMaxActiveBlocksPerMultiprocessor(&per_cu, (const void*)mega_fwd, 512, LDS_BYTES);
        if (per_cu < 1) { fprintf(stderr, "kernel_launch: occupancy query says %d blocks per CU\n", per_cu); per_cu = 1; }
        (void)hipGetLastError();
        grid = cus;
    }
    if (grid < 0) return;
    Args a{};
    for (int i = 0; i < 35; ++i) a.in[i] = (const float*)d_in[i];
    a.out = (float*)d_out; a.ws = (unsigned char*)d_ws;
#if MK_MULTI
    for (int ph = 0; ph <= NL * NPH; ++ph) { a.ph_lo = ph; a.ph_hi = ph + 1; a.coop = 0; hipLaunchKernelGGL(mega_fwd, dim3(grid), dim3(512), LDS_BYTES, stream, a); }
#else
    a.ph_lo = 0; a.ph_hi = NL * NPH + 1; a.coop = 1;
    if (hipMemsetAsync((unsigned char*)d_ws + OFF_BAR, 0, BAR_BYTES, stream) != hipSuccess) { fprintf(stderr, "memset failed\n"); return; }
    void* args[] = {&a};
    hipError_t e = hipLaunchCooperativeKernel((const void*)mega_fwd, dim3(grid), dim3(512), args, LDS_BYTES, stream);
    if (e != hipSuccess) fprintf(stderr, "cooperative launch failed: %s (grid %d)\n", hipGetErrorString(e), grid);
#endif
}
```

Measured before the change: 2.432 ms.

## Rescale RWKV scan by cumulative decay per 16-token run, dropping per-step decay multiply

The RWKV-7 prep phase now folds the per-token decay into the inputs. It scales r by the cumulative decay gamma and kx and b by its inverse, so the scan state needs only an additive update per token plus one rescale every 16 tokens. This replaces the old lagged dk/C12 correction trick. The bonus term r·kx·rk is also moved from the output phase into prep and stored per head, and the BND0 boundary copy is removed. The scan record shrinks from 28 to 20 floats, with deeper LDS prefetch, cutting load and LDS traffic. In exchange, the inverse cumulative decay over 16 steps stored in bf16 may lose precision or overflow when decays are strong.

Result: faster. 2.333 ms (-4.1%).

```diff
diff --git a/kernel.hip b/kernel.hip
--- a/kernel.hip
+++ b/kernel.hip
@@ -220,7 +220,7 @@
 constexpr size_t OFF_WIN = OFF_W, OFF_WO = OFF_WIN + (size_t)NIN * DM * 2, OFF_WGU = OFF_WO + (size_t)DM * DM * 2,
                  OFF_WD = OFF_WGU + (size_t)NGU * DM * 2, OFF_W2L = OFF_WD + (size_t)DM * DFF * 2, OFF_WEND = OFF_W2L + (size_t)N2 * K2 * 2;
 constexpr size_t OFF_VF = 30 * MiB, OFF_XN = 46 * MiB, OFF_KV = OFF_XN, OFF_YS = OFF_XN + 16 * MiB;
-constexpr size_t OFF_ZR = 78 * MiB, OFF_ZG = 126 * MiB, OFF_HFF = OFF_ZR, OFF_PRE = 174 * MiB, OFF_ZX = OFF_PRE, OFF_BND = 246 * MiB, OFF_BND0 = 249 * MiB, OFF_C12 = 250 * MiB, OFF_END = 251 * MiB;
+constexpr size_t OFF_ZR = 78 * MiB, OFF_ZG = 126 * MiB, OFF_HFF = OFF_ZR, OFF_PRE = 174 * MiB, OFF_ZX = OFF_PRE, OFF_BND = 246 * MiB, OFF_BON = 250 * MiB, OFF_G16 = 251 * MiB, OFF_END = 253 * MiB;
 static_assert(OFF_WEND <= OFF_VF, "weights fit");
 
 struct Args { const float* in[35]; float* out; unsigned char* ws; int ph_lo, ph_hi, coop, pad; };
@@ -447,12 +447,10 @@
     v[0] = __uint_as_float(u.x << 16); v[1] = __uint_as_float(u.x & 0xffff0000u); v[2] = __uint_as_float(u.y << 16); v[3] = __uint_as_float(u.y & 0xffff0000u);
     v[4] = __uint_as_float(u.z << 16); v[5] = __uint_as_float(u.z & 0xffff0000u); v[6] = __uint_as_float(u.w << 16); v[7] = __uint_as_float(u.w & 0xffff0000u); }
 __device__ __forceinline__ void store8(bf16_t* p, const float (&v)[8]) { uint4 o; o.x = pg8::cvt_pk_bf16(v[0], v[1]); o.y = pg8::cvt_pk_bf16(v[2], v[3]); o.z = pg8::cvt_pk_bf16(v[4], v[5]); o.w = pg8::cvt_pk_bf16(v[6], v[7]); *(uint4*)p = o; }
-__device__ __forceinline__ void phase_loramid(const bf16_t* ZX, bf16_t* A2, const bf16_t* ZR, bf16_t* BND, bf16_t* BND0) {
+__device__ __forceinline__ void phase_loramid(const bf16_t* ZX, bf16_t* A2, const bf16_t* ZR, bf16_t* BND) {
     const int gtid = lbid() * 512 + ltid(), gth = gridDim.x * 512;
     for (int i = gtid; i < 1024 * 192; i += gth) { const int row = i / 192, q8 = (i % 192) * 8;
         *(uint4*)(BND + (size_t)row * 1536 + q8) = *(const uint4*)(ZR + (size_t)(row * 16 + 15) * 1536 + q8); }
-    for (int i = gtid; i < 1024 * 64; i += gth) { const int row = i / 64, q8 = (i % 64) * 8;
-        *(uint4*)(BND0 + (size_t)row * 512 + q8) = *(const uint4*)(ZR + (size_t)(row * 16) * 1536 + 512 + q8); }
     for (int i = gtid; i < MT * 48; i += gth) { const int m = i / 48, cg = i % 48, c = cg * 8, t = m & (SEQ - 1);
         const bf16_t* zr = ZX + (size_t)m * 768; float p[8], q[8], o[8];
         int pc, qc, mode;
@@ -491,46 +489,39 @@
 }
 __device__ __forceinline__ void phase_rwkv_prep(CArgs& a, int l) {
     bf16_t* ZR = (bf16_t*)(a.ws + OFF_ZR); bf16_t* PRE = (bf16_t*)(a.ws + OFF_PRE); bf16_t* VF = (bf16_t*)(a.ws + OFF_VF); const bf16_t* BND = (const bf16_t*)(a.ws + OFF_BND);
-    const bf16_t* BND0 = (const bf16_t*)(a.ws + OFF_BND0); float2* C12 = (float2*)(a.ws + OFF_C12);
+    float* BON = (float*)(a.ws + OFF_BON); float* G16 = (float*)(a.ws + OFF_G16);
     const int g16 = (lbid() * 512 + ltid()) >> 4, ng16 = gridDim.x * 32, j = ltid() & 15;
     for (int g = g16; g < 8192; g += ng16) { const int hd = g & 7, run = g >> 3, c = hd * 64 + 4 * j, mbeg = run * 16;
-        const RwConst k = rw_load_const(a, l, c);
+        const RwConst k = rw_load_const(a, l, c); const f32x4 rk = *(const f32x4*)(a.in[20] + l * 512 + c);
         uint2 rp = {0u, 0u}, kp = rp, vp = rp;
         if (mbeg & (SEQ - 1)) { const uint2* bp = (const uint2*)(BND + (size_t)(run - 1) * 1536 + c); rp = bp[0]; kp = bp[128]; vp = bp[256]; }
-        const bool has_next = ((mbeg + 16) & (SEQ - 1)) != 0;
-        uint2 knext = {0u, 0u}; if (has_next) knext = *(const uint2*)(BND0 + (size_t)(run + 1) * 512 + c);
         RwTok cur = rw_load_tok(ZR, PRE, VF, l, mbeg, c);
-        f32x4 dprev = {0.f, 0.f, 0.f, 0.f}, kxprev = dprev, bprev = dprev;
-        for (int i = 0; i <= 16; ++i) { const int m = mbeg + i;
+        f32x4 gam = {1.f, 1.f, 1.f, 1.f};
+        for (int i = 0; i < 16; ++i) { const int m = mbeg + i;
             RwTok nxt = cur; if (i < 15) nxt = rw_load_tok(ZR, PRE, VF, l, m + 1, c);
-            if (i == 16) { cur.k = knext; }
-            f32x4 kq = unpack4(cur.k); kq = kq + (unpack4(kp) - kq) * k.mu_k;
+            f32x4 r = unpack4(cur.r), kq = unpack4(cur.k), v = unpack4(cur.v);
+            r = r + (unpack4(rp) - r) * k.mu_r; kq = kq + (unpack4(kp) - kq) * k.mu_k; v = v + (unpack4(vp) - v) * k.mu_v;
+            const f32x4 apre = k.a0 + unpack4(cur.apre), wv = k.w0 + unpack4(cur.wpre); f32x4 av, w;
+#pragma unroll
+            for (int q = 0; q < 4; ++q) { av[q] = sigmoidf_(apre[q]); w[q] = __expf(-__expf(-softplusf_(-wv[q]) - 0.5f)); }
             const f32x4 kkv = kq * k.k_k; const float ss = row_allreduce16(sum4(kkv * kkv));
             const float inv = 1.f / fmaxf(sqrtf(ss), 1e-12f);
-            f32x4 kk = kkv * inv; if (i == 16 && !has_next) kk = (f32x4){0.f, 0.f, 0.f, 0.f};
-            if (i > 0) {
-                const float c1 = row_allreduce16(sum4(kxprev * kk)), c2 = row_allreduce16(sum4(bprev * kk));
-                *(uint2*)(PRE + (size_t)(m - 1) * N2 + 512 + c) = pack4(dprev * kk);
-                if (j == 0) C12[(size_t)(m - 1) * 8 + hd] = make_float2(c1, c2);
-            }
-            if (i < 16) {
-                f32x4 r = unpack4(cur.r), v = unpack4(cur.v);
-                r = r + (unpack4(rp) - r) * k.mu_r; v = v + (unpack4(vp) - v) * k.mu_v;
-                const f32x4 apre = k.a0 + unpack4(cur.apre), wv = k.w0 + unpack4(cur.wpre); f32x4 av, lw;
-#pragma unroll
-                for (int q = 0; q < 4; ++q) { av[q] = sigmoidf_(apre[q]); lw[q] = -__expf(-softplusf_(-wv[q]) - 0.5f); }
-                const f32x4 kx = kq * (1.f + (av - 1.f) * k.k_a);
-                if (l) { const f32x4 vg = k.v0 + unpack4(cur.vgpre), vf = unpack4(cur.vf);
-#pragma unroll
-                    for (int q = 0; q < 4; ++q) v[q] = v[q] + (vf[q] - v[q]) * sigmoidf_(vg[q]); }
-                uint2* zr = (uint2*)(ZR + (size_t)m * 1536 + c); uint2* pr = (uint2*)(PRE + (size_t)m * N2 + c);
-                const uint2 lwp = pack4(lw), kxp = pack4(kx), bp4 = pack4(kk * av);
-                zr[0] = pack4(r); zr[128] = kxp; const uint2 vpk = pack4(v); zr[256] = vpk;
-                pr[0] = lwp; pr[384] = bp4;
-                if (l == 0) *(uint2*)(VF + (size_t)m * 512 + c) = vpk;
-                const f32x4 lwr = unpack4(lwp); dprev = (f32x4){__expf(lwr[0]), __expf(lwr[1]), __expf(lwr[2]), __expf(lwr[3])}; kxprev = unpack4(kxp); bprev = unpack4(bp4);
-                rp = cur.r; kp = cur.k; vp = cur.v; cur = nxt; }
-        }
+            const f32x4 kk = kkv * inv, kx = kq * (1.f + (av - 1.f) * k.k_a);
+            if (l) { const f32x4 vg = k.v0 + unpack4(cur.vgpre), vf = unpack4(cur.vf);
+#pragma unroll
+                for (int q = 0; q < 4; ++q) v[q] = v[q] + (vf[q] - v[q]) * sigmoidf_(vg[q]); }
+            const float bonus = row_allreduce16(sum4(r * kx * rk));
+            const f32x4 khat = kk * gam; gam = gam * w;
+            f32x4 ginv;
+#pragma unroll
+            for (int q = 0; q < 4; ++q) ginv[q] = 1.f / gam[q];
+            uint2* zr = (uint2*)(ZR + (size_t)m * 1536 + c); uint2* pr = (uint2*)(PRE + (size_t)m * N2 + c);
+            zr[0] = pack4(r * gam); zr[128] = pack4(kx * ginv); const uint2 vpk = pack4(v); zr[256] = vpk;
+            pr[128] = pack4(khat); pr[384] = pack4(kk * av * ginv);
+            if (l == 0) *(uint2*)(VF + (size_t)m * 512 + c) = vpk;
+            if (j == 0) BON[(size_t)m * 8 + hd] = bonus;
+            rp = cur.r; kp = cur.k; vp = cur.v; cur = nxt; }
+        *(f32x4*)(G16 + ((size_t)run * 8 + hd) * 64 + 4 * j) = gam;
     }
 }
 constexpr int GL_BC = 0, GL_QA = 2048, GL_QB = GL_QA + 2112, GL_QC = GL_QB + 2112, GL_KA = GL_QC + 2112, GL_KB = GL_KA + 2112, GL_KT = GL_KB + 2112,
@@ -646,15 +637,13 @@
     }
 }
 __device__ __forceinline__ void phase_rwkv_out(CArgs& a, int l) {
-    const bf16_t* ZR = (const bf16_t*)(a.ws + OFF_ZR); bf16_t* PRE = (bf16_t*)(a.ws + OFF_PRE); const bf16_t* YS = (const bf16_t*)(a.ws + OFF_YS);
+    const bf16_t* ZR = (const bf16_t*)(a.ws + OFF_ZR); bf16_t* PRE = (bf16_t*)(a.ws + OFF_PRE); const bf16_t* YS = (const bf16_t*)(a.ws + OFF_YS); const float* BON = (const float*)(a.ws + OFF_BON);
     const int g16 = (lbid() * 512 + ltid()) >> 4, ng16 = gridDim.x * 32, j = ltid() & 15;
     for (int it = g16; it < MT * 8; it += ng16) { const int m = it >> 3, hd = it & 7, c = hd * 64 + 4 * j;
-        const uint2* zr = (const uint2*)(ZR + (size_t)m * 1536 + c);
-        const f32x4 r = unpack4(zr[0]), kx = unpack4(zr[128]), v = unpack4(zr[256]);
+        const f32x4 v = unpack4(*(const uint2*)(ZR + (size_t)m * 1536 + 1024 + c));
         const f32x4 g4 = unpack4(*(const uint2*)(PRE + (size_t)m * N2 + 1024 + c));
         const f32x4 y4 = unpack4(*(const uint2*)(YS + (size_t)m * 512 + c));
-        const f32x4 rk = *(const f32x4*)(a.in[20] + l * 512 + c);
-        const float bonus = row_allreduce16(sum4(r * kx * rk));
+        const float bonus = BON[(size_t)m * 8 + hd];
         const float mean = row_allreduce16(sum4(y4)) * (1.f / 64.f); const f32x4 yc = y4 - mean;
         const float var = row_allreduce16(sum4(yc * yc)) * (1.f / 64.f); const float rs = rsqrtf(var + 64e-5f);
         const f32x4 lg = *(const f32x4*)(a.in[21] + l * 512 + c), lb = *(const f32x4*)(a.in[22] + l * 512 + c);
@@ -678,26 +667,23 @@
     }
     const int bh = bid & 31, rg = bid >> 5, b = bh >> 3, hd = bh & 7, wave = tid >> 6, lane = tid & 63;
     const int m0 = b * SEQ;
-    const bf16_t* ZR = (const bf16_t*)(a.ws + OFF_ZR); const bf16_t* PRE = (const bf16_t*)(a.ws + OFF_PRE); bf16_t* YS = (bf16_t*)(a.ws + OFF_YS);
-    constexpr int TB = 32, NBLK = SEQ / TB, REC = 28, STEP = 16 * REC, BUF = TB * STEP, PBUF = TB * 64, POFF = 2 * BUF;
+    const bf16_t* ZR = (const bf16_t*)(a.ws + OFF_ZR); const bf16_t* PRE = (const bf16_t*)(a.ws + OFF_PRE); bf16_t* YS = (bf16_t*)(a.ws + OFF_YS); const float* G16 = (const float*)(a.ws + OFF_G16);
+    constexpr int TB = 32, NBLK = SEQ / TB, REC = 20, STEP = 16 * REC, GOFF = TB * STEP, BUF = GOFF + 128, PBUF = TB * 64, POFF = 2 * BUF;
     static_assert((2 * BUF + 2 * PBUF) * 4 <= 131072, "scan LDS");
     const bool stager = wave >= 4, scanner = wave < 2; const int st = tid - 256, j = st & 15, c = hd * 64 + 4 * j, tok0 = st >> 4;
-    const float2* C12 = (const float2*)(a.ws + OFF_C12);
-    struct StRaw { u32x2 r, kx, v, lw, kk, b, cc; };
+    struct StRaw { u32x2 r, kx, v, kk, b; f32x4 g; };
     StRaw ra, rb, sa, sb;
-#define ST_LOAD(dst, m) do { const bf16_t* zr_ = ZR + (size_t)(m) * 1536 + c; const bf16_t* pr_ = PRE + (size_t)(m) * N2 + c; \
+#define ST_LOAD(dst, m) do { const bf16_t* zr_ = ZR + (size_t)(m) * 1536 + c; const bf16_t* pr_ = PRE + (size_t)(m) * N2 + c; const float* gp_ = G16 + ((size_t)((m) >> 4) * 8 + hd) * 64 + 4 * j; \
         asm volatile("global_load_dwordx2 %0, %1, off" : "=v"(dst.r) : "v"(zr_) : "memory"); \
         asm volatile("global_load_dwordx2 %0, %1, off offset:1024" : "=v"(dst.kx) : "v"(zr_) : "memory"); \
         asm volatile("global_load_dwordx2 %0, %1, off offset:2048" : "=v"(dst.v) : "v"(zr_) : "memory"); \
-        asm volatile("global_load_dwordx2 %0, %1, off" : "=v"(dst.lw) : "v"(pr_) : "memory"); \
         asm volatile("global_load_dwordx2 %0, %1, off offset:1024" : "=v"(dst.kk) : "v"(pr_) : "memory"); \
         asm volatile("global_load_dwordx2 %0, %1, off offset:3072" : "=v"(dst.b) : "v"(pr_) : "memory"); \
-        { const float2* cp_ = C12 + (size_t)(m) * 8 + hd; asm volatile("global_load_dwordx2 %0, %1, off" : "=v"(dst.cc) : "v"(cp_) : "memory"); } } while (0)
-#define ST_PIN(dst) asm volatile("" : "+v"(dst.r), "+v"(dst.kx), "+v"(dst.v), "+v"(dst.lw), "+v"(dst.kk), "+v"(dst.b), "+v"(dst.cc))
-#define ST_PUT(src, tok, blk) do { lfloat* q_ = lds + ((blk) & 1) * BUF + (tok) * STEP + j * REC; f32x4 w_ = unpack4(src.lw); \
-        w_[0] = __expf(w_[0]); w_[1] = __expf(w_[1]); w_[2] = __expf(w_[2]); w_[3] = __expf(w_[3]); \
-        *(LAS f32x4*)(q_) = w_; *(LAS f32x4*)(q_ + 4) = unpack4(src.kk); *(LAS f32x4*)(q_ + 8) = unpack4(src.b); *(LAS f32x4*)(q_ + 12) = unpack4(src.kx); \
-        *(LAS f32x4*)(q_ + 16) = unpack4(src.r); *(LAS f32x4*)(q_ + 20) = unpack4(src.v); *(LAS u32x2*)(q_ + 24) = src.cc; } while (0)
+        asm volatile("global_load_dwordx4 %0, %1, off" : "=v"(dst.g) : "v"(gp_) : "memory"); } while (0)
+#define ST_PIN(dst) asm volatile("" : "+v"(dst.r), "+v"(dst.kx), "+v"(dst.v), "+v"(dst.kk), "+v"(dst.b), "+v"(dst.g))
+#define ST_PUT(src, tok, blk) do { lfloat* q_ = lds + ((blk) & 1) * BUF + (tok) * STEP + j * REC; \
+        *(LAS f32x4*)(q_) = unpack4(src.kk); *(LAS f32x4*)(q_ + 4) = unpack4(src.b); *(LAS f32x4*)(q_ + 8) = unpack4(src.kx); *(LAS f32x4*)(q_ + 12) = unpack4(src.r); *(LAS f32x4*)(q_ + 16) = unpack4(src.v); \
+        if (((tok) & 15) == 0) *(LAS f32x4*)(lds + ((blk) & 1) * BUF + GOFF + ((tok) >> 4) * 64 + 4 * j) = src.g; } while (0)
 #define ST_REDUCE(blk) do { const int tt_ = st >> 3, w_ = (st >> 2) & 1, rl_ = st & 3; \
         const LAS unsigned short* p_ = (const LAS unsigned short*)(lds + POFF + ((blk) & 1) * PBUF) + tt_ * 128 + w_ * 64 + rl_ * 16; \
         const pg8::u32x4 a0_ = *(const LAS pg8::u32x4*)p_, a1_ = *(const LAS pg8::u32x4*)(p_ + 8); \
@@ -707,27 +693,25 @@
     if (stager) { ST_LOAD(ra, m0 + tok0); ST_LOAD(rb, m0 + tok0 + 16); asm volatile("s_waitcnt vmcnt(0)" ::: "memory"); ST_PIN(ra); ST_PIN(rb); ST_PUT(ra, tok0, 0); ST_PUT(rb, tok0 + 16, 0);
         ST_LOAD(ra, m0 + TB + tok0); ST_LOAD(rb, m0 + TB + tok0 + 16); ST_LOAD(sa, m0 + 2 * TB + tok0); ST_LOAD(sb, m0 + 2 * TB + tok0 + 16); }
     LDS_BARRIER();
-    typedef float f32x2s __attribute__((ext_vector_type(2)));
-    f32x4 S = {0.f, 0.f, 0.f, 0.f}; float dk = 0.f;
+    f32x4 S = {0.f, 0.f, 0.f, 0.f};
     const int q = lane & 15, vrow = rg * 8 + (wave & 1) * 4 + (lane >> 4);
 #define SCAN_BODY(i, XA, XB) do { \
         if (stager) { \
-            if ((i) + 1 < NBLK) { if ((i) + 2 < NBLK) asm volatile("s_waitcnt vmcnt(14)" ::: "memory"); else asm volatile("s_waitcnt vmcnt(0)" ::: "memory"); ST_PIN(XA); ST_PIN(XB); ST_PUT(XA, tok0, (i) + 1); ST_PUT(XB, tok0 + 16, (i) + 1); }     \
+            if ((i) + 1 < NBLK) { if ((i) + 2 < NBLK) asm volatile("s_waitcnt vmcnt(12)" ::: "memory"); else asm volatile("s_waitcnt vmcnt(0)" ::: "memory"); ST_PIN(XA); ST_PIN(XB); ST_PUT(XA, tok0, (i) + 1); ST_PUT(XB, tok0 + 16, (i) + 1); }     \
             if ((i) > 0) ST_REDUCE((i) - 1); \
             if ((i) + 3 < NBLK) { const int t3_ = m0 + ((i) + 3) * TB + tok0; ST_LOAD(XA, t3_); ST_LOAD(XB, t3_ + 16); } \
         } else if (scanner) { \
-            const lfloat* buf = lds + ((i) & 1) * BUF + q * REC; const lfloat* vb = lds + ((i) & 1) * BUF + (vrow >> 2) * REC + 20 + (vrow & 3); \
+            const lfloat* buf = lds + ((i) & 1) * BUF + q * REC; const lfloat* vb = lds + ((i) & 1) * BUF + (vrow >> 2) * REC + 16 + (vrow & 3); const lfloat* gb = lds + ((i) & 1) * BUF + GOFF + 4 * q; \
             LAS unsigned short* pp = (LAS unsigned short*)(lds + POFF + ((i) & 1) * PBUF) + (wave & 1) * 64 + lane; \
-            f32x4 XW[3], XK[3], XB_[3], XX[3], XR[3]; float VV[3]; f32x2s XC[3]; \
-            _Pragma("unroll") for (int t_ = 0; t_ < 2; ++t_) { const lfloat* p = buf + t_ * STEP; XW[t_] = *(const LAS f32x4*)p; XK[t_] = *(const LAS f32x4*)(p + 4); XB_[t_] = *(const LAS f32x4*)(p + 8); XX[t_] = *(const LAS f32x4*)(p + 12); XR[t_] = *(const LAS f32x4*)(p + 16); XC[t_] = *(const LAS f32x2s*)(p + 24); VV[t_] = vb[t_ * STEP]; } \
+            f32x4 XK[4], XB_[4], XX[4], XR[4]; float VV[4]; \
+            _Pragma("unroll") for (int t_ = 0; t_ < 3; ++t_) { const lfloat* p = buf + t_ * STEP; XK[t_] = *(const LAS f32x4*)p; XB_[t_] = *(const LAS f32x4*)(p + 4); XX[t_] = *(const LAS f32x4*)(p + 8); XR[t_] = *(const LAS f32x4*)(p + 12); VV[t_] = vb[t_ * STEP]; } \
             _Pragma("unroll") for (int tt = 0; tt < TB; ++tt) { \
-                if (tt + 2 < TB) { const lfloat* p = buf + (tt + 2) * STEP; const int s_ = (tt + 2) % 3; XW[s_] = *(const LAS f32x4*)p; XK[s_] = *(const LAS f32x4*)(p + 4); XB_[s_] = *(const LAS f32x4*)(p + 8); XX[s_] = *(const LAS f32x4*)(p + 12); XR[s_] = *(const LAS f32x4*)(p + 16); XC[s_] = *(const LAS f32x2s*)(p + 24); VV[s_] = vb[(tt + 2) * STEP]; } \
-                const f32x4 w = XW[tt % 3], kk = XK[tt % 3], bb = XB_[tt % 3], kx = XX[tt % 3], r = XR[tt % 3]; const float vv = VV[tt % 3]; \
-                if (XTRA_LDS) { f32x4 d0_ = *(const LAS f32x4*)(buf + tt * STEP + 4), d1_ = *(const LAS f32x4*)(buf + tt * STEP + 8); asm volatile("" :: "v"(d0_), "v"(d1_)); } \
-                const f32x2s cc = XC[tt % 3]; const float A_ = row_allreduce16(sum4(S * kk));     \
-                const float pre_ = vv * cc[0] - dk * cc[1]; \
-                S = S * w + (vv * kx - dk * bb); \
-                pp[tt * 128] = (unsigned short)(__float_as_uint(sum4(S * r)) >> 16); dk = A_ + pre_; }     \
+                if (tt + 3 < TB) { const lfloat* p = buf + (tt + 3) * STEP; const int s_ = (tt + 3) & 3; XK[s_] = *(const LAS f32x4*)p; XB_[s_] = *(const LAS f32x4*)(p + 4); XX[s_] = *(const LAS f32x4*)(p + 8); XR[s_] = *(const LAS f32x4*)(p + 12); VV[s_] = vb[(tt + 3) * STEP]; } \
+                const f32x4 kk = XK[tt & 3], bb = XB_[tt & 3], kx = XX[tt & 3], r = XR[tt & 3]; const float vv = VV[tt & 3]; \
+                const float dk = row_allreduce16(sum4(S * kk)); \
+                S = S + (vv * kx - dk * bb); \
+                pp[tt * 128] = (unsigned short)(__float_as_uint(sum4(S * r)) >> 16);     \
+                if ((tt & 15) == 15) S = S * *(const LAS f32x4*)(gb + (tt >> 4) * 64); }     \
         } \
         LDS_BARRIER(); } while (0)
     for (int i = 0; i < NBLK; i += 2) { SCAN_BODY(i, ra, rb); SCAN_BODY(i + 1, sa, sb); }
@@ -835,7 +819,7 @@
         else if (k == 1 && (PHMASK >> 1 & 1)) { phase_modnorm(l == 0 ? a.in[0] : a.out, a.in[4] + l * DM, mod, 0, XN); }
         else if (k == 2 && (PHMASK >> 2 & 1)) { pg8::Gemm g{XN, (const bf16_t*)(ws + OFF_WIN), MT, NIN, DM, DM}; pg8::StaticOrder S; S.init(MT, NIN, G, bx); pg8::EpiIn E{ZR, ZG, ZX};
             pg8::gemm_phase<pg8::EpiIn, pg8::StaticOrder, true, true>(ldsb, g, S, E); }
-        else if (k == 3 && (PHMASK >> 3 & 1)) { phase_loramid(ZX, XN, ZR, (bf16_t*)(ws + OFF_BND), (bf16_t*)(ws + OFF_BND0)); }
+        else if (k == 3 && (PHMASK >> 3 & 1)) { phase_loramid(ZX, XN, ZR, (bf16_t*)(ws + OFF_BND)); }
         else if (k == 4 && (PHMASK >> 4 & 1)) { pg8::Gemm g{XN, (const bf16_t*)(ws + OFF_W2L), MT, N2, K2, K2}; pg8::StaticOrder S; S.init(MT, N2, G, bx); pg8::EpiPlain E{PRE, N2};
             pg8::gemm_phase<pg8::EpiPlain, pg8::StaticOrder, true, true>(ldsb, g, S, E); }
         else if (k == 5 && (PHMASK >> 5 & 1)) { phase_rwkv_prep(a, l); phase_glaret_kv(a, l, ldsf); }
```
